# Performance work log

Hardware: AMD Instinct MI355X
Metric: run time of the kernel (lower is better)

## Reference

```python
"""Hybrid parallel-head-group backbone for a latent diffusion / flow-matching generator.

Inputs:
  x      (BATCH, SEQ, D_MODEL)      noisy latent tokens on a GRID_W-wide grid (row = t // GRID_W, col = t % GRID_W)
  c      (BATCH, D_MODEL)           per-sample conditioning vector (timestep + pooled condition)
  ctx    (BATCH, CTX_LEN, D_MODEL)  context tokens, an un-noised prefix sharing the trunk weights
  c_ctx  (D_MODEL,)                 learned constant modulation vector for context tokens
  per-layer weights stacked on a leading DEPTH axis.
Output:
  (BATCH, SEQ, D_MODEL) latent stream after DEPTH layers and a final RMSNorm.

Each layer: adaLN-modulated RMSNorm -> ONE combined input projection whose columns are split among
 three parallel token mixers (GQA with QK-RMSNorm and 2-D axial rotary; bidirectional HGRN2 gated
 linear recurrence with state expansion; chunked spatial-gating MLP) -> concat over head groups ->
 ONE output projection -> gated residual; then adaLN-modulated RMSNorm -> gated MLP with a centred
 depthwise convolution -> gated residual.
"""
import jax, jax.numpy as jnp
from jax import lax
import numpy as np

D_MODEL = 2048
BATCH = 4
SEQ = 4096
DEPTH = 4

CTX_LEN = 256
GRID_W = 64
EPS = 1e-6
F_MIN = 1e-30
N_MOD = 6

HEAD_DIM = 128
ATTN_HEADS = 8
ATTN_KV_HEADS = 2
ATTN_GROUP = ATTN_HEADS // ATTN_KV_HEADS
ATTN_Q_BLOCK = 128
ROPE_THETA = 10000.0
ATTN_Q_W = ATTN_HEADS * HEAD_DIM
ATTN_KV_W = ATTN_KV_HEADS * HEAD_DIM

HG_HEADS = 4
HG_DK = 128
HG_DV = 128
HG_CHUNK = 16
HG_K_W = HG_HEADS * HG_DK
HG_V_W = HG_HEADS * HG_DV

SG_GROUPS = 4
SG_DIM = 128
SG_CHUNK = 128
SG_W = SG_GROUPS * SG_DIM

D_MIX = ATTN_Q_W + HG_V_W + SG_W
IN_SIZES = (ATTN_Q_W, ATTN_KV_W, ATTN_KV_W, HG_K_W, HG_K_W, HG_K_W, HG_V_W, HG_V_W, SG_W, SG_W)
IN_COLS = 5120

D_FF = 5632
CONV_W = 3


def rms_norm(x, g):
    xf = x.astype(jnp.float32)
    y = xf * lax.rsqrt(jnp.mean(xf * xf, axis=-1, keepdims=True) + EPS)
    return (y * g.astype(jnp.float32)).astype(x.dtype)


def axial_rope_tables(n_tokens):
    rows = n_tokens // GRID_W
    row = jnp.repeat(jnp.arange(rows, dtype=jnp.float32), GRID_W)
    col = jnp.tile(jnp.arange(GRID_W, dtype=jnp.float32), rows)
    n_freq = HEAD_DIM // 4
    inv = ROPE_THETA ** (-jnp.arange(n_freq, dtype=jnp.float32) / n_freq)
    ang = jnp.concatenate([row[:, None] * inv, col[:, None] * inv], axis=-1)
    return jnp.cos(ang), jnp.sin(ang)


def apply_rope(x, cos, sin):
    xf = x.astype(jnp.float32).reshape(*x.shape[:-1], HEAD_DIM // 2, 2)
    x1, x2 = xf[..., 0], xf[..., 1]
    cs, sn = cos[None, :, None, :], sin[None, :, None, :]
    out = jnp.stack([x1 * cs - x2 * sn, x1 * sn + x2 * cs], axis=-1)
    return out.reshape(x.shape).astype(x.dtype)


def gqa_softmax(q, k, v):
    s = jnp.einsum('bqkgd,bskd->bkgqs', q, k).astype(jnp.float32) * (HEAD_DIM ** -0.5)
    p = jax.nn.softmax(s, axis=-1).astype(v.dtype)
    return jnp.einsum('bkgqs,bskd->bqkgd', p, v)


def latent_attention(q, k_all, v_all):
    B, T, H, Dh = q.shape
    nb = T // ATTN_Q_BLOCK
    qb = q.reshape(B, nb, ATTN_Q_BLOCK, ATTN_KV_HEADS, ATTN_GROUP, Dh).transpose(1, 0, 2, 3, 4, 5)
    o = lax.map(lambda qblk: gqa_softmax(qblk, k_all, v_all), qb)
    return o.transpose(1, 0, 2, 3, 4, 5).reshape(B, T, H * Dh)


def context_attention(q, k, v):
    B, L, H, Dh = q.shape
    o = gqa_softmax(q.reshape(B, L, ATTN_KV_HEADS, ATTN_GROUP, Dh), k, v)
    return o.reshape(B, L, H * Dh)


def hgrn_lower_bounds(lb_param):
    p = jax.nn.softmax(lb_param.astype(jnp.float32), axis=1)
    return jnp.cumsum(p, axis=1) - p[:, :1]


def hgrn2_gates(f_raw, lb):
    z = f_raw.astype(jnp.float32)
    lb = lb.reshape(HG_HEADS, HG_DK)
    f = lb + (1.0 - lb) * jax.nn.sigmoid(z)
    log_f = jnp.log(jnp.maximum(f, F_MIN))
    k = (1.0 - lb) * jax.nn.sigmoid(-z)
    return log_f, k


def gla_chunkwise(q, k, v, log_f, s0):
    B, T, H, K = q.shape
    V = v.shape[-1]
    C = HG_CHUNK
    N = T // C
    q, k, log_f = [a.reshape(B, N, C, H, K) for a in (q, k, log_f)]
    v = v.reshape(B, N, C, H, V)
    b = jnp.cumsum(log_f, axis=2)
    tri = jnp.tril(jnp.ones((C, C), dtype=bool))[None, None, :, :, None, None]
    diff = b[:, :, :, None] - b[:, :, None, :]
    decay = jnp.where(tri, jnp.exp(jnp.where(tri, diff, 0.0)), 0.0)
    scores = jnp.einsum('bnthk,bnshk,bntshk->bnhts', q, k, decay)
    o_intra = jnp.einsum('bnhts,bnshv->bnthv', scores, v)
    b_last = b[:, :, -1]
    q_dec = q * jnp.exp(b)
    k_dec = k * jnp.exp(b_last[:, :, None] - b)

    def step(S, xs):
        qd, kd, vv, dl = xs
        o = jnp.einsum('bthk,bhkv->bthv', qd, S)
        S = S * dl[..., None] + jnp.einsum('bthk,bthv->bhkv', kd, vv)
        return S, o

    xs = tuple(jnp.moveaxis(a, 1, 0) for a in (q_dec, k_dec, v, jnp.exp(b_last)))
    s_fin, o_inter = lax.scan(step, s0, xs)
    o = o_intra + jnp.moveaxis(o_inter, 0, 1)
    return o.reshape(B, T, H, V), s_fin


def hgrn2_direction(q_l, i_l, f_l, q_c, i_c, f_c, lb):
    B = q_l.shape[0]
    s0 = jnp.zeros((B, HG_HEADS, HG_DK, HG_DV), jnp.float32)
    logf_c, k_c = hgrn2_gates(f_c, lb)
    o_c, s_ctx = gla_chunkwise(q_c, k_c, i_c, logf_c, s0)
    logf_l, k_l = hgrn2_gates(f_l, lb)
    o_l, _ = gla_chunkwise(q_l, k_l, i_l, logf_l, s_ctx)
    return o_l, o_c


def spatial_gating(u, v, norm_g, w_s, b_s):
    B, T, _ = u.shape
    N = T // SG_CHUNK
    u = jax.nn.gelu(u)
    v = rms_norm(jax.nn.gelu(v).reshape(B, T, SG_GROUPS, SG_DIM), norm_g.reshape(SG_GROUPS, SG_DIM))
    v = v.reshape(B, N, SG_CHUNK, SG_GROUPS, SG_DIM)
    mixed = jnp.einsum('gts,bnsgd->bntgd', w_s, v) + b_s.T[:, :, None]
    return u * mixed.reshape(B, T, SG_W)


def conv_ffn(h, w_up, conv_w, conv_b, w_down):
    T = h.shape[1]
    up = h @ w_up
    pad = jnp.pad(up, ((0, 0), (CONV_W // 2, CONV_W // 2), (0, 0)))
    y = conv_b + sum(pad[:, j:j + T] * conv_w[j] for j in range(CONV_W))
    gate, val = jnp.split(y, 2, axis=-1)
    return (jax.nn.silu(gate) * val) @ w_down


def token_mixers(h, hc, w_in, q_g, k_g, lb_f, lb_b, hg_g, sg_g, sg_w, sg_b, cos, sin, need_ctx):
    B, T, _ = h.shape
    L = hc.shape[1]
    splits = np.cumsum(IN_SIZES)[:-1].tolist()
    (aq, ak, av, hq, hff, hfb, hi, hgt, su, sv) = jnp.split(h @ w_in, splits, axis=-1)
    (aqc, akc, avc, hqc, hffc, hfbc, hic, hgtc, suc, svc) = jnp.split(hc @ w_in, splits, axis=-1)

    q = apply_rope(rms_norm(aq.reshape(B, T, ATTN_HEADS, HEAD_DIM), q_g), cos, sin)
    k = apply_rope(rms_norm(ak.reshape(B, T, ATTN_KV_HEADS, HEAD_DIM), k_g), cos, sin)
    v = av.reshape(B, T, ATTN_KV_HEADS, HEAD_DIM)
    kc = rms_norm(akc.reshape(B, L, ATTN_KV_HEADS, HEAD_DIM), k_g)
    vc = avc.reshape(B, L, ATTN_KV_HEADS, HEAD_DIM)
    attn = latent_attention(q, jnp.concatenate([k, kc], axis=1), jnp.concatenate([v, vc], axis=1))

    def heads(a, d):
        return a.astype(jnp.float32).reshape(a.shape[0], a.shape[1], -1, d)
    flip = lambda a: jnp.flip(a, axis=1)
    q_l, i_l = jax.nn.silu(heads(hq, HG_DK)), heads(hi, HG_DV)
    q_c, i_c = jax.nn.silu(heads(hqc, HG_DK)), heads(hic, HG_DV)
    ff_l, fb_l, ff_c, fb_c = heads(hff, HG_DK), heads(hfb, HG_DK), heads(hffc, HG_DK), heads(hfbc, HG_DK)
    o_f, oc_f = hgrn2_direction(q_l, i_l, ff_l, q_c, i_c, ff_c, lb_f)
    o_b, oc_b = hgrn2_direction(flip(q_l), flip(i_l), flip(fb_l), flip(q_c), flip(i_c), flip(fb_c), lb_b)
    hg_out = (rms_norm(o_f + flip(o_b), hg_g).reshape(B, T, HG_V_W)
              * jax.nn.silu(hgt.astype(jnp.float32))).astype(h.dtype)

    sg = spatial_gating(su, sv, sg_g, sg_w, sg_b)

    mix = jnp.concatenate([attn, hg_out, sg], axis=-1)
    if not need_ctx:
        return mix, None
    qc = rms_norm(aqc.reshape(B, L, ATTN_HEADS, HEAD_DIM), q_g)
    attn_c = context_attention(qc, kc, vc)
    hg_c = (rms_norm(oc_f + flip(oc_b), hg_g).reshape(B, L, HG_V_W)
            * jax.nn.silu(hgtc.astype(jnp.float32))).astype(hc.dtype)
    sg_c = spatial_gating(suc, svc, sg_g, sg_w, sg_b)
    mix_c = jnp.concatenate([attn_c, hg_c, sg_c], axis=-1)
    return mix, mix_c


def setup_inputs(seed: int = 0) -> dict:
    key = jax.random.key(seed)
    ks = jax.random.split(key, 24)
    nrm = lambda k, shape, s: jax.random.normal(k, shape, jnp.float32) * s
    L = DEPTH
    return {
        "x": nrm(ks[0], (BATCH, SEQ, D_MODEL), 1.0),
        "c": nrm(ks[1], (BATCH, D_MODEL), 1.0),
        "ctx": nrm(ks[2], (BATCH, CTX_LEN, D_MODEL), 1.0),
        "c_ctx": nrm(ks[3], (D_MODEL,), 1.0),
        "w_ada": nrm(ks[4], (L, D_MODEL, N_MOD * D_MODEL), 0.5 * D_MODEL ** -0.5),
        "b_ada": nrm(ks[5], (L, N_MOD * D_MODEL), 0.02),
        "norm1_g": 1.0 + nrm(ks[6], (L, D_MODEL), 0.02),
        "w_in": nrm(ks[7], (L, D_MODEL, IN_COLS), D_MODEL ** -0.5),
        "q_norm_g": 1.0 + nrm(ks[8], (L, HEAD_DIM), 0.02),
        "k_norm_g": 1.0 + nrm(ks[9], (L, HEAD_DIM), 0.02),
        "hg_lower_bounds": nrm(ks[10], (2, L, HG_K_W), 0.1),
        "hg_norm_g": 1.0 + nrm(ks[11], (L, HG_DV), 0.02),
        "sg_norm_g": 1.0 + nrm(ks[12], (L, SG_W), 0.02),
        "sg_w": nrm(ks[13], (L, SG_GROUPS, SG_CHUNK, SG_CHUNK), SG_CHUNK ** -0.5),
        "sg_b": 1.0 + nrm(ks[14], (L, SG_GROUPS, SG_CHUNK), 0.02),
        "w_out": nrm(ks[15], (L, D_MIX, D_MODEL), D_MIX ** -0.5),
        "norm2_g": 1.0 + nrm(ks[16], (L, D_MODEL), 0.02),
        "w_up": nrm(ks[17], (L, D_MODEL, 2 * D_FF), D_MODEL ** -0.5),
        "conv_w": nrm(ks[18], (L, CONV_W, 2 * D_FF), CONV_W ** -0.5),
        "conv_b": nrm(ks[19], (L, 2 * D_FF), 0.02),
        "w_down": nrm(ks[20], (L, D_FF, D_MODEL), D_FF ** -0.5),
        "final_norm_g": 1.0 + nrm(ks[21], (D_MODEL,), 0.02),
    }


def reference(x, c, ctx, c_ctx, w_ada, b_ada, norm1_g, w_in, q_norm_g, k_norm_g,
              hg_lower_bounds, hg_norm_g, sg_norm_g, sg_w, sg_b, w_out,
              norm2_g, w_up, conv_w, conv_b, w_down, final_norm_g):
    B, T, _ = x.shape
    cos, sin = axial_rope_tables(T)
    lbs = hgrn_lower_bounds(hg_lower_bounds)
    silu_c = jax.nn.silu(c)
    silu_cc = jax.nn.silu(c_ctx)
    cx = ctx
    for l in range(DEPTH):
        need_ctx = l < DEPTH - 1
        mod = (silu_c @ w_ada[l] + b_ada[l]).reshape(B, N_MOD, 1, D_MODEL)
        mod_c = (silu_cc @ w_ada[l] + b_ada[l]).reshape(N_MOD, D_MODEL)

        h = rms_norm(x, norm1_g[l]) * (1.0 + mod[:, 1]) + mod[:, 0]
        hc = rms_norm(cx, norm1_g[l]) * (1.0 + mod_c[1]) + mod_c[0]
        mix, mix_c = token_mixers(h, hc, w_in[l], q_norm_g[l], k_norm_g[l], lbs[0, l], lbs[1, l],
                                  hg_norm_g[l], sg_norm_g[l], sg_w[l], sg_b[l], cos, sin, need_ctx)
        x = x + mod[:, 2] * (mix @ w_out[l])

        h2 = rms_norm(x, norm2_g[l]) * (1.0 + mod[:, 4]) + mod[:, 3]
        x = x + mod[:, 5] * conv_ffn(h2, w_up[l], conv_w[l], conv_b[l], w_down[l])

        if need_ctx:
            cx = cx + mod_c[2] * (mix_c @ w_out[l])
            hc2 = rms_norm(cx, norm2_g[l]) * (1.0 + mod_c[4]) + mod_c[3]
            cx = cx + mod_c[5] * conv_ffn(hc2, w_up[l], conv_w[l], conv_b[l], w_down[l])
    return rms_norm(x, final_norm_g)
```

## Files before the change

### kernel.hip

```cpp
#include <hip/hip_runtime.h>
#include <cstdio>
#include <cstdint>
#ifndef MK_ONE_LAUNCH
#define MK_ONE_LAUNCH 1
#endif
namespace pg8 {
#define PG8_LAS __attribute__((address_space(3)))
typedef unsigned short bf16_t;
typedef short bf16x8 __attribute__((ext_vector_type(8)));
typedef float f32x4 __attribute__((ext_vector_type(4)));
typedef unsigned u32x4 __attribute__((ext_vector_type(4)));
constexpr int BM = 256, BK = 64, HALF = 128, HTB = HALF * BK * 2  , STAGE_BYTES = 8 * HTB, NXCD = 8, WGM = 8;

__host__ __device__ __forceinline__ int lds_byte(int r, int c) { const int st = (r >> 4) * 2 + (c >> 5), rr = r & 15, cc = c & 31, ob = rr * 64 + cc * 2; return st * 1024 + (ob ^ (((ob >> 9) & 1) << 5)); }
__host__ __device__ __forceinline__ void stage_rc(int b, int& R, int& C) { const int st = b / 1024, sb = b % 1024, swz = sb ^ (((sb >> 9) & 1) << 5); R = (st >> 1) * 16 + swz / 64; C = (st & 1) * 32 + (swz % 64) / 2; }
__host__ __device__ __forceinline__ int perm32(int rho) { const int n = rho >> 4, i = rho & 15; return 8 * (i >> 2) + 4 * n + (i & 3); }

struct Unit { int pm, pn; };
struct Gemm { const bf16_t* A; const bf16_t* Bt; int M, N, K; };

struct StaticOrder {
    int nM, nN, nwg, G, c;
    __host__ __device__ void init(int M, int N, int G_, int c_) { nM = M / BM; nN = N / BM; nwg = nM * nN; G = G_; c = c_; }
    __host__ __device__ bool next(int i, Unit& u) const {
        const long L = (long)i * G + c; if (L >= nwg) return false;
        int wgid = (int)L; { const int q = nwg / NXCD, r = nwg % NXCD, xcd = wgid % NXCD, off = wgid / NXCD; wgid = (xcd < r ? xcd * (q + 1) : r * (q + 1) + (xcd - r) * q) + off; }
        const int nig = WGM * nN, gid = wgid / nig, fm = gid * WGM, gsz = (nM - fm) < WGM ? (nM - fm) : WGM;
        u.pm = fm + ((wgid % nig) % gsz); u.pn = (wgid % nig) / gsz; return true;
    }
    __device__ __forceinline__ void a_ready(const Unit&) const {}
    __device__ __forceinline__ void done(const Unit&) const {}
};

__device__ __forceinline__ unsigned cvt_pk_bf16(float lo, float hi) { unsigned r; asm volatile("v_cvt_pk_bf16_f32 %0, %1, %2" : "=v"(r) : "v"(lo), "v"(hi)); return r; }
typedef float f32x2 __attribute__((ext_vector_type(2)));
__device__ __forceinline__ f32x2 gelu_pk(f32x2 v) {
    const f32x2 av = __builtin_elementwise_abs(v), d = av * 0.2316418882f + 1.0f;
    f32x2 t; t.x = __builtin_amdgcn_rcpf(d.x); t.y = __builtin_amdgcn_rcpf(d.y);
    f32x2 q = t * 0.5307027145f + (-0.7265760135f); q = q * t + 0.7107068705f; q = q * t + (-0.142248368f); q = q * t + 0.127414796f; q = q * t;
    const f32x2 s = (v * v) * (-0.72134752044f);
    f32x2 e; e.x = __builtin_amdgcn_exp2f(s.x); e.y = __builtin_amdgcn_exp2f(s.y);
    const f32x2 m = v * (q * e), r = v - m;
    f32x2 o; o.x = v.x < 0.f ? m.x : r.x; o.y = v.y < 0.f ? m.y : r.y; return o;
}

template <int ACT  > struct EpiBf16 {
    static constexpr bool PERM = true, AFTER_DRAIN = false; static_assert(ACT == 0 || ACT == 1, "EpiBf16: ACT is 0 (none) or 1 (gelu_pk)");
    bf16_t* O; int ldc; const float* bias; int split_cols; size_t split_stride; float scale0;
    __device__ __forceinline__ void operator()(const f32x4 (&acc)[2][2][4][2], const Unit& u, int wr, int wc, int fr, int fq) const {
        const int row0 = u.pm * BM + wr * 64 + fr; int colt = u.pn * BM; bf16_t* base = O;
        float sc = 1.f; if (split_cols) { const int t = colt / split_cols; base += (size_t)t * split_stride; colt -= t * split_cols; if (t == 0) sc = scale0; }
        const int col0 = colt + wc * 32 + 8 * fq, bcol0 = u.pn * BM + wc * 32 + 8 * fq;
        f32x4 bv[2][2];
#pragma unroll
        for (int bj = 0; bj < 2; ++bj)
#pragma unroll
            for (int n = 0; n < 2; ++n) bv[bj][n] = bias ? *(const f32x4*)(bias + bcol0 + bj * HALF + 4 * n) : (f32x4){0.f, 0.f, 0.f, 0.f};
#pragma unroll
        for (int ai = 0; ai < 2; ++ai)
#pragma unroll
            for (int m = 0; m < 4; ++m) { bf16_t* rowp = base + (size_t)(row0 + ai * HALF + m * 16) * ldc + col0;
#pragma unroll
                for (int bj = 0; bj < 2; ++bj) { f32x4 v0 = acc[ai][bj][m][0] + bv[bj][0], v1 = acc[ai][bj][m][1] + bv[bj][1];
                    if (ACT == 1) { f32x2 a = gelu_pk((f32x2){v0[0], v0[1]}), b = gelu_pk((f32x2){v0[2], v0[3]}), c = gelu_pk((f32x2){v1[0], v1[1]}), d = gelu_pk((f32x2){v1[2], v1[3]});
                        v0 = (f32x4){a.x, a.y, b.x, b.y}; v1 = (f32x4){c.x, c.y, d.x, d.y}; }
                    v0 = v0 * sc; v1 = v1 * sc; u32x4 w; w.x = cvt_pk_bf16(v0[0], v0[1]); w.y = cvt_pk_bf16(v0[2], v0[3]); w.z = cvt_pk_bf16(v1[0], v1[1]); w.w = cvt_pk_bf16(v1[2], v1[3]);
                    *(u32x4*)(rowp + bj * HALF) = w; } }
    }
};
template <class Epi, class Sched, bool ALIGN_EPI = false, bool SP2 = false>
__device__ __forceinline__ void gemm_phase(PG8_LAS unsigned char* lds, const Gemm g, const Sched& S, const Epi& E) {
    int tid_l = threadIdx.x; asm volatile("" : "+v"(tid_l)); const int tid = tid_l, wid = __builtin_amdgcn_readfirstlane(tid >> 6), lane = tid & 63, wr = wid >> 2, wc = wid & 3, fr = lane & 15, fq = lane >> 4;
    const int K = g.K, nt = K / BK;
    unsigned voffA[2], voffB[2];
#pragma unroll
    for (int i = 0; i < 2; ++i) { int R, C; stage_rc(tid * 16 + i * 8192, R, C); const int Rb = Epi::PERM ? ((R & ~31) + perm32(R & 31)) : R;
        voffA[i] = (unsigned)(R * K + C) * 2u; voffB[i] = (unsigned)(Rb * K + C) * 2u; }
    const size_t kstep = (size_t)(BK * 2);
    const size_t hstep = (size_t)HALF * K * 2;
    const size_t tstep = 2 * hstep;
    const unsigned ldsw = (unsigned)wid * 1024u;
    const int aoff = lds_byte(wr * 64 + fr, fq * 8), boff = lds_byte(wc * 32 + fr, fq * 8);
#define PG8_SA(b, h) (((b) * 2 + (h)) * HTB)
#define PG8_SB(b, h) ((4 + (b) * 2 + (h)) * HTB)
#define PG8_STAGE(bufoff, gbase, voff) do { _Pragma("unroll") for (int _i = 0; _i < 2; ++_i) \
        __builtin_amdgcn_global_load_lds((const unsigned*)((const char*)(gbase) + (voff)[_i]), (PG8_LAS unsigned*)(lds + (bufoff) + ldsw + _i * 8192), 16, 0, 0); } while (0)
#define PG8_LDA(dst, b, h) do { _Pragma("unroll") for (int m = 0; m < 4; ++m) _Pragma("unroll") for (int k = 0; k < 2; ++k) dst[m][k] = *(const PG8_LAS bf16x8*)(lds + PG8_SA(b, h) + aoff + m * 2048 + k * 1024); } while (0)
#define PG8_LDB(dst, b, h) do { _Pragma("unroll") for (int n = 0; n < 2; ++n) _Pragma("unroll") for (int k = 0; k < 2; ++k) dst[n][k] = *(const PG8_LAS bf16x8*)(lds + PG8_SB(b, h) + boff + n * 2048 + k * 1024); } while (0)
#define PG8_MMA(ai, bj, At, Bt) do { __builtin_amdgcn_s_setprio(1); _Pragma("unroll") for (int m = 0; m < 4; ++m) _Pragma("unroll") for (int n = 0; n < 2; ++n) _Pragma("unroll") for (int k = 0; k < 2; ++k) \
        acc[ai][bj][m][n] = __builtin_amdgcn_mfma_f32_16x16x32_bf16(Bt[n][k], At[m][k], acc[ai][bj][m][n], 0, 0, 0); __builtin_amdgcn_s_setprio(0); } while (0)
#define PG8_WAIT_V(n) asm volatile("s_waitcnt vmcnt(" #n ")" ::: "memory")
#define PG8_WAIT_L(n) asm volatile("s_waitcnt lgkmcnt(" #n ")" ::: "memory")
#define PG8_BAR __builtin_amdgcn_s_barrier()
#define PG8_SCHED __builtin_amdgcn_sched_barrier(0)
    Unit cur, nxt; int ui = 0;
    if (!S.next(0, cur)) return;
    f32x4 acc[2][2][4][2];
#pragma unroll
    for (int a = 0; a < 2; ++a)
#pragma unroll
        for (int b = 0; b < 2; ++b)
#pragma unroll
            for (int m = 0; m < 4; ++m)
#pragma unroll
                for (int n = 0; n < 2; ++n) acc[a][b][m][n] = (f32x4){0.f, 0.f, 0.f, 0.f};
    bf16x8 At[4][2], B0[2][2], B1[2][2];
    const char* cA = (const char*)g.A + (size_t)cur.pm * tstep; const char* cB = (const char*)g.Bt + (size_t)cur.pn * tstep;
    S.a_ready(cur);
    if constexpr (SP2) {
        PG8_STAGE(PG8_SB(0, 0), cB, voffB); PG8_STAGE(PG8_SB(0, 1), cB + hstep, voffB); PG8_STAGE(PG8_SA(0, 0), cA, voffA); PG8_STAGE(PG8_SA(0, 1), cA + hstep, voffA);
        if (wr == 1) PG8_BAR;
        PG8_WAIT_V(2); PG8_BAR;
        PG8_STAGE(PG8_SB(1, 0), cB + kstep, voffB); PG8_STAGE(PG8_SA(1, 0), cA + kstep, voffA); PG8_STAGE(PG8_SB(1, 1), cB + hstep + kstep, voffB);
        PG8_WAIT_V(6); PG8_BAR;
    } else {
        PG8_STAGE(PG8_SB(0, 0), cB, voffB); PG8_STAGE(PG8_SA(0, 0), cA, voffA); PG8_STAGE(PG8_SB(0, 1), cB + hstep, voffB); PG8_STAGE(PG8_SA(0, 1), cA + hstep, voffA);
        if (wr == 1) PG8_BAR;
        PG8_WAIT_V(4); PG8_BAR;
        PG8_STAGE(PG8_SB(1, 0), cB + kstep, voffB); PG8_STAGE(PG8_SA(1, 0), cA + kstep, voffA); PG8_STAGE(PG8_SB(1, 1), cB + hstep + kstep, voffB);
        PG8_WAIT_V(6); PG8_BAR;
    }
    for (;;) {
        const bool has_next = S.next(ui + 1, nxt);
        const char* nA = has_next ? (const char*)g.A + (size_t)nxt.pm * tstep : cA; const char* nB = has_next ? (const char*)g.Bt + (size_t)nxt.pn * tstep : cB;
        for (int t = 0; t < nt; t += 2) {
            const bool last = (t == nt - 2);
            const char* a1 = cA + (size_t)(t + 1) * kstep;
            const char* a2 = last ? nA : cA + (size_t)(t + 2) * kstep; const char* b2 = last ? nB : cB + (size_t)(t + 2) * kstep;
            const char* a3 = a2 + kstep; const char* b3 = b2 + kstep;
            if (last && has_next) S.a_ready(nxt);
            if constexpr (SP2) {
            PG8_LDB(B0, 0, 0); PG8_LDB(B1, 0, 1); PG8_SCHED; PG8_LDA(At, 0, 0); PG8_STAGE(PG8_SA(1, 1), a1 + hstep, voffA);
            PG8_WAIT_V(8); PG8_WAIT_L(0); PG8_BAR; PG8_MMA(0, 0, At, B0); PG8_MMA(0, 1, At, B1); PG8_BAR; PG8_SCHED;
            PG8_LDA(At, 0, 1); PG8_STAGE(PG8_SB(0, 0), b2, voffB); PG8_STAGE(PG8_SB(0, 1), b2 + hstep, voffB); PG8_STAGE(PG8_SA(0, 0), a2, voffA);
            PG8_WAIT_V(8); PG8_WAIT_L(0); PG8_BAR; PG8_MMA(1, 0, At, B0); PG8_MMA(1, 1, At, B1); PG8_BAR; PG8_SCHED;
            PG8_LDB(B0, 1, 0); PG8_LDB(B1, 1, 1); PG8_SCHED; PG8_LDA(At, 1, 0); PG8_STAGE(PG8_SA(0, 1), a2 + hstep, voffA);
            PG8_WAIT_V(8); PG8_WAIT_L(0); PG8_BAR; PG8_MMA(0, 0, At, B0); PG8_MMA(0, 1, At, B1); PG8_BAR; PG8_SCHED;
            PG8_LDA(At, 1, 1); PG8_STAGE(PG8_SB(1, 0), b3, voffB); PG8_STAGE(PG8_SB(1, 1), b3 + hstep, voffB); PG8_STAGE(PG8_SA(1, 0), a3, voffA);
            PG8_WAIT_V(8); PG8_WAIT_L(0); PG8_BAR; PG8_MMA(1, 0, At, B0); PG8_MMA(1, 1, At, B1); PG8_BAR; PG8_SCHED;
            } else {
            PG8_LDB(B0, 0, 0); PG8_SCHED; PG8_LDA(At, 0, 0); PG8_STAGE(PG8_SA(1, 1), a1 + hstep, voffA);
            PG8_WAIT_L(8); PG8_BAR; PG8_WAIT_L(0); PG8_MMA(0, 0, At, B0); PG8_BAR; PG8_SCHED;
            PG8_LDB(B1, 0, 1); PG8_STAGE(PG8_SB(0, 0), b2, voffB);
            PG8_BAR; PG8_WAIT_L(0); PG8_MMA(0, 1, At, B1); PG8_BAR;
            PG8_LDA(At, 0, 1); PG8_STAGE(PG8_SA(0, 0), a2, voffA);
            PG8_BAR; PG8_WAIT_L(0); PG8_MMA(1, 0, At, B0); PG8_BAR; PG8_SCHED;
            PG8_STAGE(PG8_SB(0, 1), b2 + hstep, voffB);
            PG8_WAIT_V(6); PG8_BAR; PG8_MMA(1, 1, At, B1); PG8_BAR;
            PG8_LDB(B0, 1, 0); PG8_SCHED; PG8_LDA(At, 1, 0); PG8_STAGE(PG8_SA(0, 1), a2 + hstep, voffA);
            PG8_WAIT_L(8); PG8_BAR; PG8_WAIT_L(0); PG8_MMA(0, 0, At, B0); PG8_BAR; PG8_SCHED;
            PG8_LDB(B1, 1, 1); PG8_STAGE(PG8_SB(1, 0), b3, voffB);
            PG8_BAR; PG8_WAIT_L(0); PG8_MMA(0, 1, At, B1); PG8_BAR;
            PG8_LDA(At, 1, 1); PG8_STAGE(PG8_SA(1, 0), a3, voffA);
            PG8_BAR; PG8_WAIT_L(0); PG8_MMA(1, 0, At, B0); PG8_BAR; PG8_SCHED;
            PG8_STAGE(PG8_SB(1, 1), b3 + hstep, voffB);
            PG8_WAIT_V(6); PG8_BAR; PG8_MMA(1, 1, At, B1); PG8_BAR;
            }
        }
        if constexpr (ALIGN_EPI) { if (wr == 0) PG8_BAR; }
        if constexpr (!Epi::AFTER_DRAIN) { E(acc, cur, wr, wc, fr, fq); S.done(cur); }
        if (!has_next) break;
#pragma unroll
        for (int a = 0; a < 2; ++a)
#pragma unroll
            for (int b = 0; b < 2; ++b)
#pragma unroll
                for (int m = 0; m < 4; ++m)
#pragma unroll
                    for (int n = 0; n < 2; ++n) acc[a][b][m][n] = (f32x4){0.f, 0.f, 0.f, 0.f};
        cur = nxt; cA = nA; cB = nB; ++ui;
        if constexpr (ALIGN_EPI) { if (wr == 1) PG8_BAR; }
    }
    PG8_WAIT_V(0);
    if constexpr (!ALIGN_EPI) { if (wr == 0) PG8_BAR; }
    PG8_BAR;
    if constexpr (Epi::AFTER_DRAIN) { E.fused(acc, cur, wr, wc, fr, fq, lds, wid, lane); S.done(cur); }
#undef PG8_SA
#undef PG8_SB
#undef PG8_STAGE
#undef PG8_LDA
#undef PG8_LDB
#undef PG8_MMA
#undef PG8_WAIT_V
#undef PG8_WAIT_L
#undef PG8_BAR
#undef PG8_SCHED
}
}
constexpr int DM = 2048, NB = 4, SEQ = 4096, CTXL = 256, DEPTH = 4;
constexpr int TB = SEQ + CTXL;
constexpr int R = NB * TB;
constexpr int INC = 5120, DFF = 5632, UPC = 2 * DFF, NMODC = 6 * DM;
constexpr int C_AQ = 0, C_AK = 1024, C_AV = 1280, C_HQ = 1536, C_HFF = 2048, C_HFB = 2560, C_HI = 3072, C_HGT = 3584, C_SU = 4096, C_SV = 4608;
constexpr float EPS = 1e-6f;
constexpr int NWAVES = 8, NTHR = 512;
constexpr int NPHASE = 3 + 9 * DEPTH;

constexpr size_t MiB = 1u << 20;
constexpr size_t WS_CTL = 0, CTL_ZERO_BYTES = 4 * MiB;
constexpr size_t WS_MOD = 3 * MiB;
constexpr size_t WS_MISC = 1146 * MiB;
constexpr size_t WS_W = 4 * MiB, W_LAYER = 94 * MiB, W_IN = 0, W_OUT = 20 * MiB, W_UP = 28 * MiB, W_DN = 72 * MiB;
constexpr size_t WS_X = 380 * MiB;
constexpr size_t WS_H = 516 * MiB;
constexpr size_t WS_PROJ = 584 * MiB;
constexpr size_t WS_QN = 754 * MiB;
constexpr size_t WS_KN = 788 * MiB;
constexpr size_t WS_MIX = 797 * MiB;
constexpr size_t WS_HS = 865 * MiB;
constexpr size_t WS_HD = 897 * MiB;
constexpr size_t WS_HO = 898 * MiB;
constexpr size_t WS_UP = 584 * MiB;
constexpr size_t WS_ACT = 958 * MiB;
constexpr size_t WS_SWIN = 1 * MiB;
constexpr size_t WS_SWUP = WS_SWIN + 512 * 1024;
constexpr size_t WS_GS = 1145 * MiB;
constexpr size_t WS_END = 1147 * MiB;
constexpr size_t WS_RS = 65536;
static_assert(WS_RS + (size_t)2 * DEPTH * R * 4 <= WS_SWIN && WS_SWIN + (size_t)DEPTH * 5 * INC * 4 <= WS_SWUP && WS_SWUP + (size_t)DEPTH * 5 * UPC * 4 <= WS_MOD && WS_MOD + (size_t)DEPTH * 5 * NMODC * 4 <= CTL_ZERO_BYTES && WS_GS + (size_t)DEPTH * 2 * 5 * DM * 4 <= WS_MISC && WS_MISC + 65536 <= WS_END && WS_MOD + (size_t)DEPTH * 5 * NMODC * 4 <= WS_W, "ws map 4");
static_assert(WS_HO + (size_t)2 * R * 512 * 4 <= 966 * MiB && WS_UP + (size_t)R * UPC * 2 <= WS_ACT && WS_ACT + (size_t)R * DFF * 2 <= WS_GS, "ws map");
static_assert(WS_PROJ + (size_t)R * INC * 2 <= WS_QN && WS_QN + (size_t)R * 1024 * 2 <= WS_KN && WS_KN + (size_t)R * 256 * 2 <= WS_MIX && WS_MIX + (size_t)R * DM * 2 <= WS_HS, "ws map 2");
static_assert(WS_X + (size_t)R * DM * 4 <= WS_H && WS_H + (size_t)R * DM * 2 <= WS_PROJ && WS_W + DEPTH * W_LAYER <= WS_X, "ws map 3");
constexpr int CW_BAR = 4096;
constexpr int CW_Q0 = 64;

constexpr int RING_BYTES = 131072, LDSCTL_OFF = RING_BYTES, MISC_OFF = LDSCTL_OFF + 320, LDS_BYTES = 147456;

#define GAS __attribute__((address_space(1)))
#define LAS __attribute__((address_space(3)))
typedef unsigned short bf16;
typedef float v4f __attribute__((ext_vector_type(4)));
typedef unsigned v4u __attribute__((ext_vector_type(4)));
typedef unsigned v2u __attribute__((ext_vector_type(2)));
typedef float v2f __attribute__((ext_vector_type(2)));
typedef GAS unsigned gu32;
#define AS4 __attribute__((address_space(4)))
typedef const AS4 unsigned char* kptr_t;
#define LDS_WAIT() asm volatile("s_waitcnt lgkmcnt(0)" ::: "memory")
__device__ __forceinline__ float bf2f(unsigned u) { return __uint_as_float(u << 16); }
__device__ __forceinline__ unsigned f2bf(float f) { unsigned u = __float_as_uint(f); return (u + 0x7fffu + ((u >> 16) & 1u)) >> 16; }
__device__ __forceinline__ unsigned pk2(float lo, float hi) { return f2bf(lo) | (f2bf(hi) << 16); }
__device__ __forceinline__ unsigned cvtpk_rne(float lo, float hi) { unsigned r; asm volatile("v_cvt_pk_bf16_f32 %0, %1, %2" : "=v"(r) : "v"(lo), "v"(hi)); return r; }
__device__ __forceinline__ float dpp_f(float v, const int ctrl_unused) { return v; }
#define DPP_ADD(v, ctrl) ((v) + __builtin_bit_cast(float, __builtin_amdgcn_update_dpp(0, __builtin_bit_cast(int, (v)), (ctrl), 0xf, 0xf, false)))
__device__ __forceinline__ float wave_sum(float v) {
    v = DPP_ADD(v, 0xB1);
    v = DPP_ADD(v, 0x4E);
    v = DPP_ADD(v, 0x141);
    v = DPP_ADD(v, 0x140);
    { auto rr = __builtin_amdgcn_permlane16_swap(__float_as_uint(v), __float_as_uint(v), false, false); v = __uint_as_float(rr[0]) + __uint_as_float(rr[1]); }
    { auto rr = __builtin_amdgcn_permlane32_swap(__float_as_uint(v), __float_as_uint(v), false, false); v = __uint_as_float(rr[0]) + __uint_as_float(rr[1]); }
    return v;
}
__device__ __forceinline__ float sigm(float z) { return __builtin_amdgcn_rcpf(1.f + __expf(-z)); }
__device__ __forceinline__ float silu_f(float z) { return z * sigm(z); }
__device__ __forceinline__ float gelu_tanh(float x) {
    const float u = 0.7978845608028654f * (x + 0.044715f * x * x * x);
    const float th = 1.f - 2.f * __builtin_amdgcn_rcpf(1.f + __expf(2.f * u));
    return 0.5f * x * (1.f + th);
}
__device__ __forceinline__ v4f mfma4(float a, float b, v4f c) { return __builtin_amdgcn_mfma_f32_16x16x4f32(a, b, c, 0, 0, 0); }

#define XB_TMO      128
#define XB_XCNT(j)  (256  + 64 * (j))
#define XB_XSUB(j)  (1280 + 64 * (j))
#define XB_XGEN(j)  (2304 + 64 * (j))
#define XB_TOP      3328
#define XB_TOPGEN   3392
#define XCD_BAR_WORDS 3456
#define XB_SPIN_CAP (1u << 18)
__device__ __forceinline__ unsigned xb_ld(unsigned* p)              { return __hip_atomic_load(p, __ATOMIC_RELAXED, __HIP_MEMORY_SCOPE_AGENT); }
__device__ __forceinline__ unsigned xb_add(unsigned* p, unsigned v) { return __hip_atomic_fetch_add(p, v, __ATOMIC_RELAXED, __HIP_MEMORY_SCOPE_AGENT); }
__device__ __forceinline__ unsigned xb_xcc_id() { return (unsigned)__builtin_amdgcn_s_getreg((3 << 11) | 20) & 0xFu; }
#define XB_SPIN(cond, bar) do { unsigned _sp = 0; while (cond) { __builtin_amdgcn_s_sleep(1); \
    if ((++_sp & 255u) == 0u) { if (xb_ld(&(bar)[XB_TMO])) break; if (_sp > XB_SPIN_CAP) { atomicAdd(&(bar)[XB_TMO], 1u); break; } } } } while (0)
struct XcdBarrier { unsigned* bar; unsigned x; volatile LAS unsigned* st; };
__device__ __forceinline__ XcdBarrier xcd_barrier_post(unsigned* bar, volatile LAS unsigned* st) {
    XcdBarrier b; b.bar = bar; b.x = xb_xcc_id(); b.st = st;
    if (threadIdx.x == 0) (void)xb_add(&bar[XB_XCNT(b.x)], 1u);
    return b;
}
__device__ __forceinline__ void xcd_barrier_complete(unsigned* bar, unsigned x, unsigned& nloc, unsigned& nx) {
    const unsigned G = gridDim.x * gridDim.y * gridDim.z;
    unsigned sum, cnt, mine, sp = 0u;
    for (;;) {
        sum = 0u; cnt = 0u; mine = 0u;
#pragma unroll
        for (unsigned j = 0; j < 16; ++j) { const unsigned c = xb_ld(&bar[XB_XCNT(j)]); sum += c; cnt += (c > 0u) ? 1u : 0u; mine = (j == x) ? c : mine; }
        if (sum == G) break;
        __builtin_amdgcn_s_sleep(1);
        if ((++sp & 255u) == 0u) { if (xb_ld(&bar[XB_TMO])) break; if (sp > XB_SPIN_CAP) { atomicAdd(&bar[XB_TMO], 1u); break; } }
    }
    nloc = mine > 0u ? mine : 1u; nx = cnt > 0u ? cnt : 1u;
}
__device__ __forceinline__ void xcd_barrier(const XcdBarrier& b) {
    asm volatile("s_waitcnt vmcnt(0)" ::: "memory");
    __syncthreads();
    if (threadIdx.x == 0) {
        unsigned* bar = b.bar;
        __builtin_amdgcn_s_waitcnt(0);
        unsigned nloc = b.st[0], nx = b.st[1];
        if (nloc == 0u) { xcd_barrier_complete(bar, b.x, nloc, nx); b.st[0] = nloc; b.st[1] = nx; }
        const unsigned old = xb_add(&bar[XB_XSUB(b.x)], 1u);
        const unsigned gen = old / nloc;
        if (old + 1u == (gen + 1u) * nloc) {
            __builtin_amdgcn_fence(__ATOMIC_RELEASE, "agent");
            asm volatile("s_waitcnt vmcnt(0)" ::: "memory");
            const unsigned og = xb_add(&bar[XB_TOP], 1u);
            const unsigned tg = og / nx;
            if (og + 1u == (tg + 1u) * nx) xb_add(&bar[XB_TOPGEN], 1u);
            else XB_SPIN(xb_ld(&bar[XB_TOPGEN]) == tg, bar);
            __builtin_amdgcn_fence(__ATOMIC_ACQUIRE, "agent");
            xb_add(&bar[XB_XGEN(b.x)], 1u);
            asm volatile("s_waitcnt vmcnt(0)" ::: "memory");
        } else {
            XB_SPIN(xb_ld(&bar[XB_XGEN(b.x)]) == gen, bar);
            __builtin_amdgcn_fence(__ATOMIC_ACQUIRE, "agent");
            asm volatile("s_waitcnt vmcnt(0)" ::: "memory");
        }
    }
    __syncthreads();
}

struct TileOrder : pg8::StaticOrder {
    bool skip;
    __device__ void init2(int N, int G_, int c_, bool skip_) { skip = skip_; init(skip_ ? NB * SEQ : R, N, G_, c_); }
    __device__ bool next(int i, pg8::Unit& u) const { if (!pg8::StaticOrder::next(i, u)) return false; if (skip) u.pm += u.pm >> 4; return true; }
};
__device__ __forceinline__ unsigned cvt_pk2(float lo, float hi) { unsigned r; asm volatile("v_cvt_pk_bf16_f32 %0, %1, %2" : "=v"(r) : "v"(lo), "v"(hi)); return r; }
template <bool MAKE_H>
struct EpiResGate {
    static constexpr bool PERM = false, AFTER_DRAIN = false;
    float* X; const float* mod_l; int jg; bf16* H; const float* gs; float* rs;
    const float* xin; const float* cin;
    __device__ __forceinline__ void operator()(const pg8::f32x4 (&acc)[2][2][4][2], const pg8::Unit& u, int wr, int wc, int fr, int fq) const {
        const int b = u.pm / 17, jt = u.pm - b * 17, mrow = (jt == 16 ? 4 : b);
        const float* gp = mod_l + (size_t)mrow * NMODC + (size_t)jg * DM;
        const float* gsp = gs + (size_t)mrow * DM;
        const int col0 = u.pn * 256 + wc * 32 + 4 * fq;
        pg8::f32x4 gv[2][2];
#pragma unroll
        for (int bj = 0; bj < 2; ++bj)
#pragma unroll
            for (int n = 0; n < 2; ++n) gv[bj][n] = *(const pg8::f32x4*)(gp + col0 + bj * 128 + n * 16);
#pragma unroll
        for (int ai = 0; ai < 2; ++ai)
#pragma unroll
            for (int m = 0; m < 4; ++m) { const int row = u.pm * 256 + ai * 128 + wr * 64 + m * 16 + fr; const size_t off = (size_t)row * DM + col0; float ss = 0.f;
                const float* src = xin ? (jt == 16 ? cin + ((size_t)b * CTXL + (row - u.pm * 256)) * DM : xin + ((size_t)b * SEQ + jt * 256 + (row - u.pm * 256)) * DM) + col0 : X + off;
#pragma unroll
                for (int bj = 0; bj < 2; ++bj)
#pragma unroll
                    for (int n = 0; n < 2; ++n) { pg8::f32x4* p = (pg8::f32x4*)(X + off + bj * 128 + n * 16); const pg8::f32x4 xn = *(const pg8::f32x4*)(src + bj * 128 + n * 16) + gv[bj][n] * acc[ai][bj][m][n]; *p = xn;
                        if (MAKE_H) { ss += (xn[0] * xn[0] + xn[1] * xn[1]) + (xn[2] * xn[2] + xn[3] * xn[3]);
                            const pg8::f32x4 hv = xn * *(const pg8::f32x4*)(gsp + col0 + bj * 128 + n * 16);
                            v2u w; w.x = cvt_pk2(hv[0], hv[1]); w.y = cvt_pk2(hv[2], hv[3]); *(v2u*)(H + off + bj * 128 + n * 16) = w; } }
                if (MAKE_H) { ss += __shfl_xor(ss, 16); ss += __shfl_xor(ss, 32); if (fq == 0) unsafeAtomicAdd(rs + row, ss); }
                if (m & 1) asm volatile("" ::: "memory"); }
    }
};
struct EpiBf16N {
    static constexpr bool PERM = true, AFTER_DRAIN = false;
    bf16* O; int ldc; const float* rs; const float* sw;
    __device__ __forceinline__ void operator()(const pg8::f32x4 (&acc)[2][2][4][2], const pg8::Unit& u, int wr, int wc, int fr, int fq) const {
        const int b = u.pm / 17, jt = u.pm - b * 17, mrow = (jt == 16 ? 4 : b);
        const int row0 = u.pm * 256 + wr * 64 + fr, col0 = u.pn * 256 + wc * 32 + 8 * fq;
        const float* swp = sw + (size_t)mrow * ldc + col0;
        pg8::f32x4 bv[2][2];
#pragma unroll
        for (int bj = 0; bj < 2; ++bj)
#pragma unroll
            for (int n = 0; n < 2; ++n) bv[bj][n] = *(const pg8::f32x4*)(swp + bj * 128 + 4 * n);
#pragma unroll
        for (int ai = 0; ai < 2; ++ai)
#pragma unroll
            for (int m = 0; m < 4; ++m) { const int row = row0 + ai * 128 + m * 16; const float rstd = 1.0f / sqrtf(rs[row] * (1.f / DM) + EPS);
                bf16* rowp = O + (size_t)row * ldc + col0;
#pragma unroll
                for (int bj = 0; bj < 2; ++bj) { const pg8::f32x4 v0 = acc[ai][bj][m][0] * rstd + bv[bj][0], v1 = acc[ai][bj][m][1] * rstd + bv[bj][1];
                    pg8::u32x4 w; w.x = cvt_pk2(v0[0], v0[1]); w.y = cvt_pk2(v0[2], v0[3]); w.z = cvt_pk2(v1[0], v1[1]); w.w = cvt_pk2(v1[2], v1[3]);
                    *(pg8::u32x4*)(rowp + bj * 128) = w; } }
    }
};

namespace att {
using bf16x8 = __attribute__((ext_vector_type(8))) short;
using s16x4  = __attribute__((ext_vector_type(4))) short;
using f32x16 = __attribute__((ext_vector_type(16))) float;
using u32x4  = __attribute__((ext_vector_type(4))) unsigned;
constexpr int   D = 128, NW = 8, QBLK = 32, KVBLK = 64;
constexpr float SCALE = 0.088388347648318440f;
constexpr float THR = 8.f;
constexpr int LDQ = 1024, LDK = 256, LDV = INC, LDO = DM;
constexpr size_t SHM_V = KVBLK * D * 2, SHM_K = KVBLK * D * 2, SHM_ATTN = 2 * SHM_V + 2 * SHM_K + NW * 64 * 4;
#define KSWZ(row, colB) ((row) * 256 + ((colB) ^ (((row) & 7) << 4)))
#define SBAR() __builtin_amdgcn_sched_barrier(0)
__device__ __forceinline__ int crow(int r, int hi) { return (r & 3) + 8 * (r >> 2) + 4 * hi; }
__device__ __forceinline__ unsigned cvtpk(float lo, float hi) { unsigned r; asm volatile("v_cvt_pk_bf16_f32 %0, %1, %2" : "=v"(r) : "v"(lo), "v"(hi)); return r; }
__device__ __forceinline__ void partialSM(f32x16& p0, f32x16& p1, float& m_reg, float& mn, float& alpha) {
  constexpr float C = SCALE * 1.4426950408889634f;
  float pmax = p0[0]; for (int r = 1; r < 16; ++r) pmax = fmaxf(pmax, p0[r]); for (int r = 0; r < 16; ++r) pmax = fmaxf(pmax, p1[r]);
  { auto rr = __builtin_amdgcn_permlane32_swap(__float_as_uint(pmax), __float_as_uint(pmax), false, false);
    pmax = fmaxf(__uint_as_float(rr[0]), __uint_as_float(rr[1])); }
  if (__builtin_expect(__all(pmax - m_reg <= THR / SCALE), 1)) { mn = m_reg; alpha = 1.f; }
  else { mn = fmaxf(m_reg, pmax); alpha = __builtin_amdgcn_exp2f((m_reg - mn) * C); m_reg = mn; }
  float mnC = -mn * C;
  for (int r = 0; r < 16; ++r) p0[r] = fmaf(p0[r], C, mnC); for (int r = 0; r < 16; ++r) p1[r] = fmaf(p1[r], C, mnC);
  for (int r = 0; r < 16; ++r) p0[r] = __builtin_amdgcn_exp2f(p0[r]);
}
__device__ __forceinline__ void finishSM(f32x16& p0, f32x16& p1, float alpha, float& l_reg, bf16x8& pa0, bf16x8& pa1, bf16x8& pa2, bf16x8& pa3) {
  for (int r = 0; r < 16; ++r) p1[r] = __builtin_amdgcn_exp2f(p1[r]);
  float ps = 0; for (int r = 0; r < 16; ++r) ps += p0[r]; for (int r = 0; r < 16; ++r) ps += p1[r];
  { auto rr = __builtin_amdgcn_permlane32_swap(__float_as_uint(ps), __float_as_uint(ps), false, false);
    ps = __uint_as_float(rr[0]) + __uint_as_float(rr[1]); }
  l_reg = l_reg * alpha + ps;
#define PK4(P, BASE, OUT) do { unsigned a0 = cvtpk(P[BASE + 0], P[BASE + 1]), a1 = cvtpk(P[BASE + 2], P[BASE + 3]);   \
    unsigned b0 = cvtpk(P[BASE + 4], P[BASE + 5]), b1 = cvtpk(P[BASE + 6], P[BASE + 7]);                              \
    auto r0 = __builtin_amdgcn_permlane32_swap(a0, b0, false, false); auto r1 = __builtin_amdgcn_permlane32_swap(a1, b1, false, false); \
    u32x4 w = {r0[0], r1[0], r0[1], r1[1]}; OUT = *reinterpret_cast<bf16x8*>(&w); } while (0)
  PK4(p0, 0, pa0); PK4(p0, 8, pa1); PK4(p1, 0, pa2); PK4(p1, 8, pa3);
#undef PK4
}
__device__ __forceinline__ void qkt(f32x16& p0, f32x16& p1, const bf16* Ks, const bf16x8* qr, int r32, int hi) {
  p0 = f32x16{}; p1 = f32x16{};
  for (int d0 = 0; d0 < 8; ++d0) { int cb = (d0 * 16 + hi * 8) * 2;
    bf16x8 b0 = *reinterpret_cast<const bf16x8*>((const char*)Ks + KSWZ(r32, cb));
    bf16x8 b1 = *reinterpret_cast<const bf16x8*>((const char*)Ks + KSWZ(32 + r32, cb));
    p0 = __builtin_amdgcn_mfma_f32_32x32x16_bf16(b0, qr[d0], p0, 0, 0, 0);
    p1 = __builtin_amdgcn_mfma_f32_32x32x16_bf16(b1, qr[d0], p1, 0, 0, 0); }
}
__device__ __forceinline__ int v_st(int k, int c) { const int kk = (k & ~0xC) | ((k & 4) << 1) | ((k & 8) >> 1); return ((kk >> 3) * 4 + (c >> 5)) * 512 + ((kk & 7) * 32 + (c & 31)) * 2; }
__device__ __forceinline__ int v_rd_base(int lane) { return ((lane & 3) << 3) | (((lane >> 2) & 3) << 6) | (((lane >> 4) & 1) << 5) | (((lane >> 5) & 1) << 8); }
constexpr int v_rd_off(int d0, int ks, int half) { return d0 * 512 + ks * 4096 + half * 2048; }
template <int OFF> __device__ __forceinline__ s16x4 tr_read(int vb) {
  s16x4 r; asm volatile("ds_read_b64_tr_b16 %0, %1 offset:%2" : "=&v"(r) : "v"(vb), "i"(OFF) : "memory"); return r;
}
template <int D0> __device__ __forceinline__ void pv_one(f32x16& od, int vb, bf16x8 pa0, bf16x8 pa1, bf16x8 pa2, bf16x8 pa3) {
  const s16x4 l0 = tr_read<v_rd_off(D0, 0, 0)>(vb), h0 = tr_read<v_rd_off(D0, 0, 1)>(vb), l1 = tr_read<v_rd_off(D0, 1, 0)>(vb), h1 = tr_read<v_rd_off(D0, 1, 1)>(vb);
  const s16x4 l2 = tr_read<v_rd_off(D0, 2, 0)>(vb), h2 = tr_read<v_rd_off(D0, 2, 1)>(vb), l3 = tr_read<v_rd_off(D0, 3, 0)>(vb), h3 = tr_read<v_rd_off(D0, 3, 1)>(vb);
  asm volatile("s_waitcnt lgkmcnt(0)" ::: "memory"); SBAR();
#define PK(L, H) (bf16x8){L[0], L[1], L[2], L[3], H[0], H[1], H[2], H[3]}
  od = __builtin_amdgcn_mfma_f32_32x32x16_bf16(pa0, PK(l0, h0), od, 0, 0, 0);
  od = __builtin_amdgcn_mfma_f32_32x32x16_bf16(pa1, PK(l1, h1), od, 0, 0, 0);
  od = __builtin_amdgcn_mfma_f32_32x32x16_bf16(pa2, PK(l2, h2), od, 0, 0, 0);
  od = __builtin_amdgcn_mfma_f32_32x32x16_bf16(pa3, PK(l3, h3), od, 0, 0, 0);
#undef PK
}
__device__ __forceinline__ void pv_d0(f32x16* o, int vb, bf16x8 pa0, bf16x8 pa1, bf16x8 pa2, bf16x8 pa3) {
  pv_one<0>(o[0], vb, pa0, pa1, pa2, pa3); pv_one<1>(o[1], vb, pa0, pa1, pa2, pa3); pv_one<2>(o[2], vb, pa0, pa1, pa2, pa3); pv_one<3>(o[3], vb, pa0, pa1, pa2, pa3);
}
__device__ __forceinline__ void attn_dense_body(const bf16* __restrict__ Qb, const bf16* __restrict__ Kh, const bf16* __restrict__ Vh,
                                                bf16* __restrict__ Ob, int seq, char* lds) {
  int tid_l = threadIdx.x; asm volatile("" : "+v"(tid_l)); const int tid = tid_l, wid = tid >> 6, lane = tid & 63, r32 = lane & 31, hi = lane >> 5;
  bf16* V_lds = (bf16*)lds; bf16* K_lds = (bf16*)(lds + 2 * SHM_V);
  float* ws = (float*)(lds + 2 * SHM_V + 2 * SHM_K) + wid * 64; float* li_l = ws; float* al_l = ws + 32;
  float m_reg = -1e30f, l_reg = 0; f32x16 o[4] = {}; bf16x8 qr[8];
  const bf16* Qw = Qb + (long)(wid * QBLK + r32) * LDQ + hi * 8;
#pragma unroll
  for (int d0 = 0; d0 < 8; ++d0) qr[d0] = *reinterpret_cast<const bf16x8*>(Qw + d0 * 16);
  const int sr = tid >> 4, sc = (tid & 15) * 8, vst0 = v_st(sr, sc), vst1 = v_st(32 + sr, sc);
  const int vb0 = (int)(uintptr_t)V_lds + v_rd_base(lane);
  struct { bf16x8 vs0, vs1, ks0, ks1; } sr_[2];
#define SLOAD(i, k0) do { sr_[i].vs0 = *reinterpret_cast<const bf16x8*>(&Vh[(long)((k0) + sr) * LDV + sc]); sr_[i].vs1 = *reinterpret_cast<const bf16x8*>(&Vh[(long)((k0) + 32 + sr) * LDV + sc]); \
    sr_[i].ks0 = *reinterpret_cast<const bf16x8*>(&Kh[(long)((k0) + sr) * LDK + sc]); sr_[i].ks1 = *reinterpret_cast<const bf16x8*>(&Kh[(long)((k0) + 32 + sr) * LDK + sc]); } while (0)
#define SWRITE(b, i) do { *(bf16x8*)((char*)V_lds + (b) * SHM_V + vst0) = sr_[i].vs0;          \
    *(bf16x8*)((char*)V_lds + (b) * SHM_V + vst1) = sr_[i].vs1; int kc = sc * 2;               \
    *(bf16x8*)((char*)K_lds + (b) * SHM_K + KSWZ(sr, kc)) = sr_[i].ks0;                       \
    *(bf16x8*)((char*)K_lds + (b) * SHM_K + KSWZ(32 + sr, kc)) = sr_[i].ks1; } while (0)
#define SWAIT() asm volatile("s_waitcnt vmcnt(4)" ::: "memory")
#define RESC(a) do { if (__any((a) < 1.f)) { if (hi == 0) al_l[r32] = (a); asm volatile("s_waitcnt lgkmcnt(0)" ::: "memory"); \
    for (int d = 0; d < 4; ++d) for (int r = 0; r < 16; ++r) o[d][r] *= al_l[crow(r, hi)]; } } while (0)
  f32x16 pA0, pA1, pB0, pB1; float mnA, mnB, alA, alB; bf16x8 pa0, pa1, pa2, pa3; const int NT = seq / KVBLK;
  constexpr int SE = 0, SO = 1;
  SLOAD(SE, 0); asm volatile("s_waitcnt vmcnt(0)" ::: "memory"); SWRITE(0, SE); __syncthreads();
  qkt(pA0, pA1, K_lds, qr, r32, hi); partialSM(pA0, pA1, m_reg, mnA, alA);
  SLOAD(SO, KVBLK); if (2 < NT) SLOAD(SE, 2 * KVBLK);
  SWAIT(); SWRITE(1, SO); __syncthreads();
  for (int j = 1; j + 1 < NT; j += 2) {
    SBAR(); qkt(pB0, pB1, (bf16*)((char*)K_lds + SHM_K), qr, r32, hi);
    finishSM(pA0, pA1, alA, l_reg, pa0, pa1, pa2, pa3); SBAR();
    SLOAD(SO, (j + 2) * KVBLK); SBAR();
    pv_d0(o, vb0, pa0, pa1, pa2, pa3); partialSM(pB0, pB1, m_reg, mnB, alB);
    __syncthreads(); SWAIT(); SWRITE(0, SE);
    RESC(alB); __syncthreads();
    SBAR(); qkt(pA0, pA1, K_lds, qr, r32, hi);
    finishSM(pB0, pB1, alB, l_reg, pa0, pa1, pa2, pa3); SBAR();
    if (j + 3 < NT) SLOAD(SE, (j + 3) * KVBLK); SBAR();
    pv_d0(o, vb0 + (int)SHM_V, pa0, pa1, pa2, pa3); partialSM(pA0, pA1, m_reg, mnA, alA);
    __syncthreads(); SWAIT(); SWRITE(1, SO);
    RESC(alA); __syncthreads();
  }
  SBAR(); qkt(pB0, pB1, (bf16*)((char*)K_lds + SHM_K), qr, r32, hi);
  finishSM(pA0, pA1, alA, l_reg, pa0, pa1, pa2, pa3); SBAR();
  pv_d0(o, vb0, pa0, pa1, pa2, pa3); partialSM(pB0, pB1, m_reg, mnB, alB);
  __syncthreads(); RESC(alB);
  finishSM(pB0, pB1, alB, l_reg, pa0, pa1, pa2, pa3); SBAR();
  pv_d0(o, vb0 + (int)SHM_V, pa0, pa1, pa2, pa3);
  if (hi == 0) li_l[r32] = l_reg; asm volatile("s_waitcnt lgkmcnt(0)" ::: "memory");
  float rli[16];
#pragma unroll
  for (int r = 0; r < 16; ++r) rli[r] = __builtin_amdgcn_rcpf(li_l[crow(r, hi)]);
  bf16* Ow = Ob + (long)(wid * QBLK) * LDO;
#pragma unroll
  for (int r = 0; r < 16; ++r) { int orow = crow(r, hi);
    for (int d0 = 0; d0 < 4; ++d0) Ow[(long)orow * LDO + d0 * 32 + r32] = (bf16)f2bf(o[d0][r] * rli[r]); }
  __syncthreads();
#undef SLOAD
#undef SWRITE
#undef SWAIT
#undef RESC
}
}

struct Args { const float* in[22]; float* out; unsigned char* ws; int ph_lo, ph_hi; };
enum { I_X = 0, I_C, I_CTX, I_CCTX, I_WADA, I_BADA, I_N1G, I_WIN, I_QG, I_KG, I_LBP, I_HGG, I_SGG, I_SGW, I_SGB, I_WOUT, I_N2G, I_WUP, I_CW, I_CB, I_WDN, I_FNG };

__device__ __forceinline__ void p0_mod(const float* cin, const float* ccin, const float* wada, const float* bada, LAS unsigned char* lds, float* MOD, int tid, int lane, int wave, int bx, int G) {
    LAS float* sc = (LAS float*)lds;
    LAS float* red = (LAS float*)(lds + 40960);
    for (int i = tid; i < 5 * DM; i += NTHR) { const int r = i >> 11, k = i & 2047; const float v = r < 4 ? cin[r * DM + k] : ccin[k]; sc[i] = silu_f(v); }
    __syncthreads();
    for (int it = bx; it < 768; it += G) {
        const int cb = it >> 2, kq = it & 3, l = cb / 48, n0 = (cb % 48) * 256, kbase = 512 * kq + 64 * wave;
        const float* wp = wada + ((size_t)l * DM + kbase) * NMODC + n0 + 4 * lane;
        v4f acc[5];
#pragma unroll
        for (int r = 0; r < 5; ++r) acc[r] = (v4f){0.f, 0.f, 0.f, 0.f};
#pragma unroll 16
        for (int k = 0; k < 64; ++k) {
            const v4f w = *(const v4f*)(wp + (size_t)k * NMODC);
#pragma unroll
            for (int r = 0; r < 5; ++r) { const float s = sc[r * DM + kbase + k]; acc[r] += w * s; }
        }
#pragma unroll
        for (int r = 0; r < 5; ++r) *(LAS v4f*)(red + (wave * 5 + r) * 256 + 4 * lane) = acc[r];
        __syncthreads();
        for (int o = tid; o < 1280; o += NTHR) { const int r = o >> 8, ci = o & 255; float s = (kq == 0) ? bada[l * NMODC + n0 + ci] : 0.f;
#pragma unroll
            for (int w = 0; w < 8; ++w) s += red[(w * 5 + r) * 256 + ci];
            unsafeAtomicAdd(MOD + (size_t)(l * 5 + r) * NMODC + n0 + ci, s); }
        __syncthreads();
    }
}
template <bool SWACC>
__device__ __forceinline__ void p0_transpose_item(const float* W, int K, int N, bf16* WT, LAS float* scr, int item, int lane, float* sw, const float* sh) {
    const int nblk = N / 32, kb = item / nblk, nb = item % nblk, k0 = 64 * kb, n0 = 32 * nb;
#pragma unroll 8
    for (int i = 0; i < 32; ++i) { const int kk = 2 * i + (lane >> 5); scr[kk * 33 + (lane & 31)] = W[(size_t)(k0 + kk) * N + n0 + (lane & 31)]; }
    LDS_WAIT(); asm volatile("" ::: "memory");
    const int c = lane & 7;
#pragma unroll
    for (int j = 0; j < 4; ++j) { const int n = (lane >> 3) + 8 * j; const LAS float* s = scr + (8 * c) * 33 + n;
        v4u o; o.x = pk2(s[0 * 33], s[1 * 33]); o.y = pk2(s[2 * 33], s[3 * 33]); o.z = pk2(s[4 * 33], s[5 * 33]); o.w = pk2(s[6 * 33], s[7 * 33]);
        *(GAS v4u*)(WT + (size_t)(n0 + n) * K + k0 + 8 * c) = o; }
    if (SWACC) {
        const int n = lane & 31, kh = lane >> 5; float s5[5] = {0.f, 0.f, 0.f, 0.f, 0.f};
        const float* shp = sh + k0 + 32 * kh; const LAS float* tp = scr + (32 * kh) * 33 + n;
#pragma unroll
        for (int q = 0; q < 8; ++q) { const float w0 = tp[(4 * q) * 33], w1 = tp[(4 * q + 1) * 33], w2 = tp[(4 * q + 2) * 33], w3 = tp[(4 * q + 3) * 33];
#pragma unroll
            for (int r = 0; r < 5; ++r) { const v4f s = *(const v4f*)(shp + (size_t)r * NMODC + 4 * q); s5[r] += (s.x * w0 + s.y * w1) + (s.z * w2 + s.w * w3); } }
#pragma unroll
        for (int r = 0; r < 5; ++r) { s5[r] += __shfl_xor(s5[r], 32); if (lane < 32) unsafeAtomicAdd(sw + (size_t)r * N + n0 + n, s5[r]); }
    }
    LDS_WAIT(); asm volatile("" ::: "memory");
}
constexpr int CI_IN = (DM / 64) * (INC / 32), CI_OUT = (DM / 64) * (DM / 32), CI_UP = (DM / 64) * (UPC / 32), CI_DN = (DFF / 64) * (DM / 32);
template <int SEL>
__device__ __forceinline__ void convert_item(int l, int r, kptr_t kp, unsigned char* ws, LAS float* scr, int lane);
template <int SEL> constexpr int convert_count() { return ((SEL & 1) ? CI_IN : 0) + ((SEL & 2) ? CI_OUT : 0) + ((SEL & 4) ? CI_UP : 0) + ((SEL & 8) ? CI_DN : 0); }
__device__ __forceinline__ void norm_phase(const float* X, bf16* H, const float* g, const float* mod_l, int jshift, int jscale, bool skip_ctx, int gw, int NGW, int lane) {
    for (int m = gw; m < R; m += NGW) {
        const int b = m / TB, t = m - b * TB; const bool isc = t >= SEQ; if (isc && skip_ctx) continue;
        const float* mrow = mod_l + (size_t)(isc ? 4 : b) * NMODC;
        const v4f* xr = (const v4f*)(X + (size_t)m * DM) + lane;
        v4f v[8]; float ss = 0.f;
#pragma unroll
        for (int j = 0; j < 8; ++j) { v[j] = xr[64 * j]; ss += (v[j].x * v[j].x + v[j].y * v[j].y) + (v[j].z * v[j].z + v[j].w * v[j].w); }
        const float rstd = 1.0f / sqrtf(wave_sum(ss) * (1.f / DM) + EPS);
#pragma unroll
        for (int j = 0; j < 8; ++j) { const int c = 4 * lane + 256 * j;
            const v4f gg = *(const v4f*)(g + c), sh = *(const v4f*)(mrow + jshift * DM + c), sc = *(const v4f*)(mrow + jscale * DM + c);
            const v4f y = v[j] * rstd * gg * (1.f + sc) + sh;
            v2u w; w.x = pk2(y.x, y.y); w.y = pk2(y.z, y.w);
            *(v2u*)(H + (size_t)m * DM + c) = w; }
    }
}
__device__ __forceinline__ void qknorm_phase(const bf16* PROJ, bf16* QN, bf16* KN, const float* qg, const float* kg, const float* rcos, const float* rsin, int gw, int NGW, int lane) {
    const float qg0 = qg[2 * lane], qg1 = qg[2 * lane + 1], kg0 = kg[2 * lane], kg1 = kg[2 * lane + 1];
#pragma unroll 1
    for (int m0 = 4 * gw; m0 < R; m0 += 4 * NGW) {
        unsigned w2[4][10];
#pragma unroll
        for (int rr = 0; rr < 4; ++rr)
#pragma unroll
            for (int hh = 0; hh < 10; ++hh) w2[rr][hh] = *(const unsigned*)(PROJ + (size_t)(m0 + rr) * INC + hh * 128 + 2 * lane);
#pragma unroll
        for (int rr = 0; rr < 4; ++rr) {
            const int m = m0 + rr, b = m / TB, t = m - b * TB; const bool lat = t < SEQ;
            float cs = 1.f, sn = 0.f;
            if (lat) { const int pos = (lane < 32) ? (t >> 6) : (t & 63); cs = rcos[pos * 32 + (lane & 31)]; sn = rsin[pos * 32 + (lane & 31)]; }
#pragma unroll
            for (int hh = 0; hh < 10; ++hh) {
                const float x1 = bf2f(w2[rr][hh] & 0xffffu), x2 = bf2f(w2[rr][hh] >> 16);
                const float rstd = __builtin_amdgcn_rsqf(wave_sum(x1 * x1 + x2 * x2) * (1.f / 128.f) + EPS);
                const float y1 = x1 * rstd * (hh < 8 ? qg0 : kg0), y2 = x2 * rstd * (hh < 8 ? qg1 : kg1);
                const float o1 = y1 * cs - y2 * sn, o2 = y1 * sn + y2 * cs;
                bf16* dst = hh < 8 ? QN + (size_t)m * 1024 + hh * 128 + 2 * lane : KN + (size_t)m * 256 + (hh - 8) * 128 + 2 * lane;
                *(unsigned*)dst = cvtpk_rne(o1, o2);
            }
        }
    }
}
typedef short hbf16x8 __attribute__((ext_vector_type(8)));
__device__ __forceinline__ v4f mfma_bf(v4u a, v4u b, v4f c) { return __builtin_amdgcn_mfma_f32_16x16x32_bf16(__builtin_bit_cast(hbf16x8, a), __builtin_bit_cast(hbf16x8, b), c, 0, 0, 0); }
__device__ __forceinline__ unsigned cvtpk_hw(float lo, float hi) { unsigned r; asm volatile("v_cvt_pk_bf16_f32 %0, %1, %2" : "=v"(r) : "v"(lo), "v"(hi)); return r; }
constexpr int SG_PB = 272;
__device__ __forceinline__ void sg_unit(int b, int n, int g, int l, const bf16* PROJ, bf16* MIX, const float* sgg, const float* sgw, const float* sgb, LAS unsigned char* Vt, int tid, int lane, int wave) {
    const int row0 = b * TB + n * 128, c4 = lane >> 4, l15 = lane & 15;
    v4u wf[4];
    {   const float* W = sgw + ((size_t)(l * 4 + g) * 128 + 16 * wave + l15) * 128 + 8 * c4;
#pragma unroll
        for (int ks = 0; ks < 4; ++ks) { const v4f a0 = *(const v4f*)(W + 32 * ks), a1 = *(const v4f*)(W + 32 * ks + 4);
            wf[ks].x = cvtpk_hw(a0.x, a0.y); wf[ks].y = cvtpk_hw(a0.z, a0.w); wf[ks].z = cvtpk_hw(a1.x, a1.y); wf[ks].w = cvtpk_hw(a1.z, a1.w); } }
    const size_t orow = (size_t)(row0 + 16 * wave + l15);
    v2u uraw[8];
#pragma unroll
    for (int dt = 0; dt < 8; ++dt) uraw[dt] = *(const v2u*)(PROJ + orow * INC + C_SU + g * 128 + 16 * dt + 4 * c4);
    const float bsv = sgb[(l * 4 + g) * 128 + 16 * wave + l15];
    {
        const int s = tid >> 2, q = tid & 3;
        const v4u* src = (const v4u*)(PROJ + (size_t)(row0 + s) * INC + C_SV + g * 128 + 32 * q);
        float ge[32]; float ss = 0.f;
#pragma unroll
        for (int i = 0; i < 4; ++i) { const v4u w = src[i];
#pragma unroll
            for (int e = 0; e < 4; ++e) { const float a0 = gelu_tanh(bf2f(w[e] & 0xffffu)), a1 = gelu_tanh(bf2f(w[e] >> 16)); ge[8 * i + 2 * e] = a0; ge[8 * i + 2 * e + 1] = a1; ss += a0 * a0 + a1 * a1; } }
        ss += __shfl_xor(ss, 1); ss += __shfl_xor(ss, 2);
        const float rstd = 1.0f / sqrtf(ss * (1.f / 128.f) + EPS);
        const float* gp = sgg + g * 128 + 32 * q;
#pragma unroll
        for (int i = 0; i < 32; ++i) *(LAS bf16*)(Vt + (32 * q + i) * SG_PB + 2 * s) = (bf16)(cvtpk_hw(ge[i] * rstd * gp[i], 0.f) & 0xffffu);
    }
    __syncthreads();
#pragma unroll
    for (int dt = 0; dt < 8; ++dt) {
        v4f acc = (v4f){0.f, 0.f, 0.f, 0.f};
#pragma unroll
        for (int ks = 0; ks < 4; ++ks) acc = mfma_bf(*(const LAS v4u*)(Vt + (16 * dt + l15) * SG_PB + (32 * ks + 8 * c4) * 2), wf[ks], acc);
        const float u0 = gelu_tanh(bf2f(uraw[dt].x & 0xffffu)), u1 = gelu_tanh(bf2f(uraw[dt].x >> 16)), u2 = gelu_tanh(bf2f(uraw[dt].y & 0xffffu)), u3 = gelu_tanh(bf2f(uraw[dt].y >> 16));
        v2u o; o.x = cvtpk_hw(u0 * (acc[0] + bsv), u1 * (acc[1] + bsv)); o.y = cvtpk_hw(u2 * (acc[2] + bsv), u3 * (acc[3] + bsv));
        *(v2u*)(MIX + orow * DM + 1536 + g * 128 + 16 * dt + 4 * c4) = o;
    }
    __syncthreads();
}

__device__ __forceinline__ int hg_row(int b, int dir, int P) {
    if (P < CTXL) return b * TB + SEQ + (dir ? CTXL - 1 - P : P);
    const int t = P - CTXL; return b * TB + (dir ? SEQ - 1 - t : t);
}
constexpr int NCH = 136, SCH = 17, NSC = NCH / SCH;
constexpr size_t WS_QF = 966 * MiB, WS_KF = 1000 * MiB, WS_VF = 1034 * MiB, WS_PF = 1068 * MiB, WS_DF = 1077 * MiB;
static_assert(WS_DF + (size_t)32 * NCH * 512 <= WS_GS, "fragment buffers inside the mixer-half scratch");
constexpr int PL_DD = 53248  , PL_T = 0, PL_QF = 4096, PL_KF = PL_QF + 8192, PL_VF = PL_KF + 8192, PL_PF = PL_VF + 8192, PL_QP = PL_PF + 2048, PL_KP1 = PL_QP + 8704, PL_KP0 = PL_KP1 + 8704;

__device__ __forceinline__ unsigned bf1(float x) { return cvtpk_hw(x, 0.f) & 0xffffu; }
__device__ __forceinline__ void hgrn_pre(int l, const bf16* PROJ, const float* LBS, unsigned char* QF, unsigned char* KF, unsigned char* VF, unsigned char* PF, float* DF, float* HS, float* HD,
                                         LAS unsigned char* L, int bx, int G, int tid, int lane, int wave) {
    const int kp = lane, jj = wave, c4 = lane >> 4, l15 = lane & 15;
    constexpr float LOG2E = 1.4426950408889634f, CLAMP2 = 115.f;
    LAS v2f* T = (LAS v2f*)(L + PL_T);
    unsigned zr[4], qr[4], vr[4];
#define PRE_LOAD(it_) do { const int ch_ = (it_) / NCH, ci_ = (it_) - ch_ * NCH, dir_ = ch_ & 1, bh_ = ch_ >> 1, h_ = bh_ & 3; \
        const bf16* pr_ = PROJ + (size_t)hg_row(bh_ >> 2, dir_, 32 * ci_ + 4 * jj) * INC + h_ * 128 + 2 * kp; const long st_ = dir_ ? -(long)INC : (long)INC; const int cf_ = dir_ ? C_HFB : C_HFF; \
        _Pragma("unroll") for (int i = 0; i < 4; ++i) { zr[i] = *(const unsigned*)(pr_ + cf_); qr[i] = *(const unsigned*)(pr_ + C_HQ); vr[i] = *(const unsigned*)(pr_ + C_HI); pr_ += st_; } } while (0)
#pragma unroll 1
    for (int s = bx; s < 32 * NSC; s += G) {
    v4f acc[8], dprod[8];
#pragma unroll
    for (int kt = 0; kt < 8; ++kt) { acc[kt] = (v4f){0.f, 0.f, 0.f, 0.f}; dprod[kt] = (v4f){1.f, 1.f, 1.f, 1.f}; }
    const int it0 = (s >> 3) * NCH + (s & 7) * SCH;
    PRE_LOAD(it0);
#pragma unroll 1
    for (int it = it0; it < it0 + SCH; ++it) {
        const int chain = it / NCH;
        const int dir = chain & 1, h = (chain >> 1) & 3;
        const v2f lb2 = *(const v2f*)(LBS + (dir * DEPTH + l) * 512 + h * 128 + 2 * kp);
        float cs[2][4], kk[2][4], qq[2][4];
#pragma unroll
        for (int i = 0; i < 4; ++i)
#pragma unroll
            for (int e = 0; e < 2; ++e) {
                float z = bf2f(e ? zr[i] >> 16 : zr[i] & 0xffffu); z = fminf(fmaxf(z, -40.f), 40.f);
                const float q = bf2f(e ? qr[i] >> 16 : qr[i] & 0xffffu);
                qq[e][i] = q * __builtin_amdgcn_rcpf(1.f + __builtin_amdgcn_exp2f(-q * LOG2E));
                const float lb = e ? lb2.y : lb2.x, oml = 1.f - lb;
                const float ez = __builtin_amdgcn_exp2f(-z * LOG2E), sg = __builtin_amdgcn_rcpf(1.f + ez);
                cs[e][i] = __builtin_amdgcn_logf(fmaxf(lb + oml * sg, 1e-30f)); kk[e][i] = oml * ez * sg;
            }
        v2u vfa, vfb;
        vfa.x = (vr[0] & 0xffffu) | (vr[1] << 16); vfa.y = (vr[2] & 0xffffu) | (vr[3] << 16);
        vfb.x = (vr[0] >> 16) | (vr[1] & 0xffff0000u); vfb.y = (vr[2] >> 16) | (vr[3] & 0xffff0000u);
        if (it + 1 < it0 + SCH) PRE_LOAD(it + 1);
#pragma unroll
        for (int e = 0; e < 2; ++e)
#pragma unroll
            for (int i = 1; i < 4; ++i) cs[e][i] += cs[e][i - 1];
        T[jj * 64 + kp] = (v2f){cs[0][3], cs[1][3]};
        __syncthreads();
        v2f pre = (v2f){0.f, 0.f}, bend = pre, b15 = pre;
#pragma unroll
        for (int w = 0; w < 8; ++w) { const v2f t = T[w * 64 + kp]; bend += t; if (w < 4) b15 += t; if (w < jj) pre += t; }
        LAS unsigned char* qfp = L + PL_QF + (((jj >> 2) * 4 + (kp >> 4)) * 64 + ((kp >> 1) & 3) * 16 + 4 * (jj & 3)) * 16 + (4 * ((kp >> 3) & 1) + 2 * (kp & 1)) * 2;
        LAS unsigned char* qpp = L + PL_QP + (4 * jj) * 272 + 4 * kp;
        float kh[2][4];
#pragma unroll
        for (int i = 0; i < 4; ++i) {
            float qt[2], qp[2], kp1[2], kp0[2];
#pragma unroll
            for (int e = 0; e < 2; ++e) {
                const float bi = (e ? pre.y : pre.x) + cs[e][i], be = e ? bend.y : bend.x, bm = e ? b15.y : b15.x;
                qt[e] = qq[e][i] * __builtin_amdgcn_exp2f(bi);
                kh[e][i] = kk[e][i] * __builtin_amdgcn_exp2f(be - bi);
                qp[e] = (jj < 4) ? qt[e] : qq[e][i] * __builtin_amdgcn_exp2f(bi - bm);
                kp1[e] = kk[e][i] * __builtin_amdgcn_exp2f(fminf(bm - bi, CLAMP2));
                kp0[e] = (jj < 4) ? kk[e][i] * __builtin_amdgcn_exp2f(fminf(-bi, CLAMP2)) : 0.f;
            }
            *(LAS unsigned*)(qfp + i * 16) = cvtpk_hw(qt[0], qt[1]);
            *(LAS unsigned*)(qpp + i * 272) = cvtpk_hw(qp[0], qp[1]);
            *(LAS unsigned*)(qpp + (PL_KP1 - PL_QP) + i * 272) = cvtpk_hw(kp1[0], kp1[1]);
            if (jj < 4) *(LAS unsigned*)(qpp + (PL_KP0 - PL_QP) + i * 272) = cvtpk_hw(kp0[0], kp0[1]);
        }
        {
            const int ka = 2 * kp, fo = ((ka >> 4) * 64 + (jj >> 1) * 16 + (ka & 15)) * 16 + 8 * (jj & 1);
            v2u w0, w1; w0.x = cvtpk_hw(kh[0][0], kh[0][1]); w0.y = cvtpk_hw(kh[0][2], kh[0][3]); w1.x = cvtpk_hw(kh[1][0], kh[1][1]); w1.y = cvtpk_hw(kh[1][2], kh[1][3]);
            *(LAS v2u*)(L + PL_KF + fo) = w0; *(LAS v2u*)(L + PL_KF + fo + 16) = w1;
            *(LAS v2u*)(L + PL_VF + fo) = vfa; *(LAS v2u*)(L + PL_VF + fo + 16) = vfb; }
        if (jj == 0) { const v2f dd = (v2f){__builtin_amdgcn_exp2f(bend.x), __builtin_amdgcn_exp2f(bend.y)}; *(v2f*)(DF + (size_t)it * 128 + 2 * kp) = dd; *(LAS v2f*)(L + PL_DD + 8 * kp) = dd; }
        __syncthreads();
        if (wave < 3) {
            const LAS unsigned char* qa = L + PL_QP + ((wave == 0 ? 0 : 16) + l15) * 272 + c4 * 16;
            const LAS unsigned char* kb = (wave == 0 ? L + PL_KP0 + l15 * 272 : L + PL_KP1 + ((wave == 2 ? 16 : 0) + l15) * 272) + c4 * 16;
            v4f p = (v4f){0.f, 0.f, 0.f, 0.f};
#pragma unroll
            for (int s = 0; s < 4; ++s) p = mfma_bf(*(const LAS v4u*)(qa + s * 64), *(const LAS v4u*)(kb + s * 64), p);
            const int mt = wave == 0 ? 0 : 1, sidx = (wave == 2 ? 16 : 0) + l15;
#pragma unroll
            for (int r = 0; r < 4; ++r) { const int tl = 4 * c4 + r; const float v = (wave == 1 || l15 <= tl) ? p[r] : 0.f;
                *(LAS bf16*)(L + PL_PF + (mt * 64 + (sidx >> 3) * 16 + tl) * 16 + (sidx & 7) * 2) = (bf16)bf1(v); }
        } else if (wave == 3) {
            if (lane < 32) { unsigned zz; asm volatile("v_mov_b32 %0, 0" : "=v"(zz)); *(LAS v4u*)(L + PL_PF + (32 + lane) * 16) = (v4u){zz, zz, zz, zz}; }
        }
        __syncthreads();
        if ((s & 7) < NSC - 1) {
            const v4u vfr = *(const LAS v4u*)(L + PL_VF + (wave * 64 + lane) * 16);
#pragma unroll
            for (int kt = 0; kt < 8; ++kt) { const v4f d = *(const LAS v4f*)(L + PL_DD + (16 * kt + 4 * c4) * 4);
                acc[kt] = acc[kt] * d; acc[kt] = mfma_bf(*(const LAS v4u*)(L + PL_KF + (kt * 64 + lane) * 16), vfr, acc[kt]); dprod[kt] = dprod[kt] * d; }
        }
        *(v4u*)(QF + (size_t)it * 8192 + tid * 16) = *(const LAS v4u*)(L + PL_QF + tid * 16);
        *(v4u*)(KF + (size_t)it * 8192 + tid * 16) = *(const LAS v4u*)(L + PL_KF + tid * 16);
        *(v4u*)(VF + (size_t)it * 8192 + tid * 16) = *(const LAS v4u*)(L + PL_VF + tid * 16);
        if (tid < 128) *(v4u*)(PF + (size_t)it * 2048 + tid * 16) = *(const LAS v4u*)(L + PL_PF + tid * 16);
    }
    if ((s & 7) < NSC - 1) {
        float* slot = HS + (size_t)s * 16384;
#pragma unroll
        for (int kt = 0; kt < 8; ++kt)
#pragma unroll
            for (int r = 0; r < 4; ++r) slot[(16 * kt + 4 * c4 + r) * 128 + 16 * wave + l15] = acc[kt][r];
        if (wave == 0 && l15 == 0) {
#pragma unroll
            for (int kt = 0; kt < 8; ++kt) *(v4f*)(HD + (size_t)s * 128 + 16 * kt + 4 * c4) = dprod[kt];
        }
    }
    __syncthreads();
    }
#undef PRE_LOAD
}
constexpr int HU_Q = 0, HU_K = 8192, HU_P = 16384, HU_D = 18432, HU_SLOT = 18944;
template <bool WITH_OUT>
__device__ __forceinline__ void hgrn_unit2(int chain, int sc, const unsigned char* QF, const unsigned char* KF, const unsigned char* VF, const unsigned char* PF, const float* DF,
                                           float* HS, float* HD, float* HO, LAS unsigned char* L, int tid, int lane, int wave) {
    const int dir = chain & 1, bh = chain >> 1, b = bh >> 2, h = bh & 3, c4 = lane >> 4, l15 = lane & 15;
    v4f acc[8], dprod[8];
    const size_t item0 = (size_t)chain * NCH + sc * SCH;
    v4u rq, rk, rp, rd;
#define HU_LOAD(it_) do { if (WITH_OUT) rq = *(const v4u*)(QF + (it_) * 8192 + tid * 16); rk = *(const v4u*)(KF + (it_) * 8192 + tid * 16); \
        if (WITH_OUT && tid < 128) rp = *(const v4u*)(PF + (it_) * 2048 + tid * 16); if (tid < 32) rd = *(const v4u*)((const unsigned char*)DF + (it_) * 512 + tid * 16); } while (0)
#define HU_WRITE(s_) do { LAS unsigned char* sl_ = L + (s_) * HU_SLOT; if (WITH_OUT) *(LAS v4u*)(sl_ + HU_Q + tid * 16) = rq; *(LAS v4u*)(sl_ + HU_K + tid * 16) = rk; \
        if (WITH_OUT && tid < 128) *(LAS v4u*)(sl_ + HU_P + tid * 16) = rp; if (tid < 32) *(LAS v4u*)(sl_ + HU_D + tid * 16) = rd; } while (0)
    HU_LOAD(item0);
    v4u vf = ((const v4u*)(VF + item0 * 8192))[wave * 64 + lane];
    if (WITH_OUT && sc > 0) {
        const float* slot = HS + (size_t)(chain * NSC + sc - 1) * 16384;
#pragma unroll
        for (int kt = 0; kt < 8; ++kt)
#pragma unroll
            for (int r = 0; r < 4; ++r) acc[kt][r] = slot[(16 * kt + 4 * c4 + r) * 128 + 16 * wave + l15];
    } else {
#pragma unroll
        for (int kt = 0; kt < 8; ++kt) acc[kt] = (v4f){0.f, 0.f, 0.f, 0.f};
    }
#pragma unroll
    for (int kt = 0; kt < 8; ++kt) dprod[kt] = (v4f){1.f, 1.f, 1.f, 1.f};
    HU_WRITE(0);
    __syncthreads();
#pragma unroll 1
    for (int step = 0; step < SCH; ++step) {
        const LAS unsigned char* sl = L + (step & 1) * HU_SLOT;
        v4u vfn = vf;
        if (step < SCH - 1) { HU_LOAD(item0 + step + 1); vfn = ((const v4u*)(VF + (item0 + step + 1) * 8192))[wave * 64 + lane]; }
        if (WITH_OUT) {
            v4u sb[4];
#pragma unroll
            for (int ks = 0; ks < 4; ++ks) { sb[ks].x = cvtpk_hw(acc[2 * ks][0], acc[2 * ks][1]); sb[ks].y = cvtpk_hw(acc[2 * ks][2], acc[2 * ks][3]);
                sb[ks].z = cvtpk_hw(acc[2 * ks + 1][0], acc[2 * ks + 1][1]); sb[ks].w = cvtpk_hw(acc[2 * ks + 1][2], acc[2 * ks + 1][3]); }
#pragma unroll
            for (int mt = 0; mt < 2; ++mt) {
                v4f o = (v4f){0.f, 0.f, 0.f, 0.f};
#pragma unroll
                for (int ks = 0; ks < 4; ++ks) o = mfma_bf(*(const LAS v4u*)(sl + HU_Q + ((mt * 4 + ks) * 64 + lane) * 16), sb[ks], o);
                o = mfma_bf(*(const LAS v4u*)(sl + HU_P + (mt * 64 + lane) * 16), vf, o);
#pragma unroll
                for (int r = 0; r < 4; ++r) { const int row = hg_row(b, dir, 32 * (sc * SCH + step) + 16 * mt + 4 * c4 + r);
                    HO[((size_t)dir * R + row) * 512 + h * 128 + 16 * wave + l15] = o[r]; }
            }
        }
#pragma unroll
        for (int kt = 0; kt < 8; ++kt) { const v4f d = *(const LAS v4f*)(sl + HU_D + (16 * kt + 4 * c4) * 4);
            acc[kt] = acc[kt] * d; acc[kt] = mfma_bf(*(const LAS v4u*)(sl + HU_K + (kt * 64 + lane) * 16), vf, acc[kt]); if (!WITH_OUT) dprod[kt] = dprod[kt] * d; }
        if (step < SCH - 1) HU_WRITE((step + 1) & 1);
        vf = vfn;
        __syncthreads();
    }
#undef HU_LOAD
#undef HU_WRITE
    if (!WITH_OUT) {
        float* slot = HS + (size_t)(chain * NSC + sc) * 16384;
#pragma unroll
        for (int kt = 0; kt < 8; ++kt)
#pragma unroll
            for (int r = 0; r < 4; ++r) slot[(16 * kt + 4 * c4 + r) * 128 + 16 * wave + l15] = acc[kt][r];
        if (wave == 0 && l15 == 0) {
#pragma unroll
            for (int kt = 0; kt < 8; ++kt) *(v4f*)(HD + (chain * NSC + sc) * 128 + 16 * kt + 4 * c4) = dprod[kt];
        }
    }
}
__device__ __forceinline__ void hgrn_scan(float* HS, const float* HD, int gtid, int NT) {
    for (int e = gtid; e < 32 * 4096; e += NT) {
        const int chain = e >> 12, q4 = e & 4095, k = q4 >> 5;
        v4f* p = (v4f*)(HS + (size_t)chain * NSC * 16384) + q4; const float* dp = HD + chain * NSC * 128 + k;
        v4f tmp[NSC - 1]; float dd[NSC - 1];
#pragma unroll
        for (int s = 0; s < NSC - 1; ++s) { tmp[s] = p[(size_t)s * 4096]; dd[s] = dp[s * 128]; }
        v4f st = (v4f){0.f, 0.f, 0.f, 0.f};
#pragma unroll
        for (int s = 0; s < NSC - 1; ++s) { st = st * dd[s] + tmp[s]; p[(size_t)s * 4096] = st; }
    }
}
__device__ __forceinline__ void hg_combine(const float* HO, const bf16* PROJ, bf16* MIX, const float* hgg, bool skip_ctx, int gw, int NGW, int lane) {
    const float g0 = hgg[2 * lane], g1 = hgg[2 * lane + 1];
#pragma unroll 1
    for (int m0 = 4 * gw; m0 < R; m0 += 4 * NGW) {
        const int b = m0 / TB, t = m0 - b * TB; if (t >= SEQ && skip_ctx) continue;
        v2f a[4][4], c[4][4]; unsigned w2[4][4];
#pragma unroll
        for (int rr = 0; rr < 4; ++rr)
#pragma unroll
            for (int h = 0; h < 4; ++h) { const float* p0 = HO + (size_t)(m0 + rr) * 512 + h * 128 + 2 * lane;
                a[rr][h] = *(const v2f*)p0; c[rr][h] = *(const v2f*)(p0 + (size_t)R * 512);
                w2[rr][h] = *(const unsigned*)(PROJ + (size_t)(m0 + rr) * INC + C_HGT + h * 128 + 2 * lane); }
#pragma unroll
        for (int rr = 0; rr < 4; ++rr)
#pragma unroll
            for (int h = 0; h < 4; ++h) {
                const float o0 = a[rr][h].x + c[rr][h].x, o1 = a[rr][h].y + c[rr][h].y;
                const float rstd = __builtin_amdgcn_rsqf(wave_sum(o0 * o0 + o1 * o1) * (1.f / 128.f) + EPS);
                const float y0 = o0 * rstd * g0 * silu_f(bf2f(w2[rr][h] & 0xffffu)), y1 = o1 * rstd * g1 * silu_f(bf2f(w2[rr][h] >> 16));
                *(unsigned*)(MIX + (size_t)(m0 + rr) * DM + 1024 + h * 128 + 2 * lane) = cvtpk_rne(y0, y1);
            }
    }
}
__device__ __forceinline__ void conv_act_phase(const bf16* UP, bf16* ACT, const float* cw, const float* cb, bool skip_ctx, int gtid, int NT) {
    constexpr int NOCT = DFF / 8, NSTRIP = R / 32;
    for (int it = gtid; it < NSTRIP * NOCT; it += NT) {
        const int strip = it / NOCT, oc = it - strip * NOCT, wi = strip % (TB / 32), c0 = oc * 8;
        if (skip_ctx && wi >= SEQ / 32) continue;
        const bool seg_start = (wi == 0 || wi == SEQ / 32), seg_end = (wi == SEQ / 32 - 1 || wi == TB / 32 - 1);
        float w[2][3][8], bb[2][8];
#pragma unroll
        for (int hlf = 0; hlf < 2; ++hlf) {
#pragma unroll
            for (int jj = 0; jj < 3; ++jj) { const v4f a0 = *(const v4f*)(cw + (size_t)jj * UPC + hlf * DFF + c0), a1 = *(const v4f*)(cw + (size_t)jj * UPC + hlf * DFF + c0 + 4);
                w[hlf][jj][0] = a0.x; w[hlf][jj][1] = a0.y; w[hlf][jj][2] = a0.z; w[hlf][jj][3] = a0.w; w[hlf][jj][4] = a1.x; w[hlf][jj][5] = a1.y; w[hlf][jj][6] = a1.z; w[hlf][jj][7] = a1.w; }
            const v4f b0 = *(const v4f*)(cb + hlf * DFF + c0), b1 = *(const v4f*)(cb + hlf * DFF + c0 + 4);
            bb[hlf][0] = b0.x; bb[hlf][1] = b0.y; bb[hlf][2] = b0.z; bb[hlf][3] = b0.w; bb[hlf][4] = b1.x; bb[hlf][5] = b1.y; bb[hlf][6] = b1.z; bb[hlf][7] = b1.w;
        }
        const size_t r0 = (size_t)strip * 32;
        v4u pg = (v4u){0u, 0u, 0u, 0u}, pv = pg, cg, cvv, ng, nv;
        if (!seg_start) { pg = *(const v4u*)(UP + (r0 - 1) * UPC + c0); pv = *(const v4u*)(UP + (r0 - 1) * UPC + DFF + c0); }
        cg = *(const v4u*)(UP + r0 * UPC + c0); cvv = *(const v4u*)(UP + r0 * UPC + DFF + c0);
#pragma unroll 2
        for (int i = 0; i < 32; ++i) {
            if (i < 31 || !seg_end) { ng = *(const v4u*)(UP + (r0 + i + 1) * UPC + c0); nv = *(const v4u*)(UP + (r0 + i + 1) * UPC + DFF + c0); }
            else { ng = (v4u){0u, 0u, 0u, 0u}; nv = ng; }
            v4u o;
#pragma unroll
            for (int q = 0; q < 4; ++q) {
                float res[2];
#pragma unroll
                for (int e = 0; e < 2; ++e) {
                    const int ci = 2 * q + e;
                    const float gp = e ? bf2f(pg[q] >> 16) : bf2f(pg[q] & 0xffffu), gc = e ? bf2f(cg[q] >> 16) : bf2f(cg[q] & 0xffffu), gn = e ? bf2f(ng[q] >> 16) : bf2f(ng[q] & 0xffffu);
                    const float vp = e ? bf2f(pv[q] >> 16) : bf2f(pv[q] & 0xffffu), vc = e ? bf2f(cvv[q] >> 16) : bf2f(cvv[q] & 0xffffu), vn = e ? bf2f(nv[q] >> 16) : bf2f(nv[q] & 0xffffu);
                    const float yg = bb[0][ci] + w[0][0][ci] * gp + w[0][1][ci] * gc + w[0][2][ci] * gn;
                    const float yv = bb[1][ci] + w[1][0][ci] * vp + w[1][1][ci] * vc + w[1][2][ci] * vn;
                    res[e] = silu_f(yg) * yv;
                }
                o[q] = pk2(res[0], res[1]);
            }
            *(v4u*)(ACT + (r0 + i) * DFF + c0) = o;
            pg = cg; pv = cvv; cg = ng; cvv = nv;
        }
    }
}

__device__ __forceinline__ kptr_t kargs_fresh() { kptr_t p = (kptr_t)__builtin_amdgcn_kernarg_segment_ptr(); asm volatile("" : "+s"(p)); return p; }
#define KIN(i)  (*(const float* const AS4*)(kp + 8 * (i)))
#define KOUT()  (*(float* const AS4*)(kp + 176))
#define KWS()   (*(unsigned char* const AS4*)(kp + 184))
#define PH_BEGIN \
    int tid = threadIdx.x; asm volatile("" : "+v"(tid)); \
    const int lane = tid & 63, wave = __builtin_amdgcn_readfirstlane(tid >> 6); \
    int bx = blockIdx.x; asm volatile("" : "+s"(bx)); int G = gridDim.x; asm volatile("" : "+s"(G)); \
    const int gw = bx * NWAVES + wave, NGW = G * NWAVES, gtid = bx * NTHR + tid, NT = G * NTHR; \
    const kptr_t kp = kargs_fresh(); unsigned char* const ws = KWS(); \
    (void)lane; (void)gw; (void)NGW; (void)gtid; (void)NT; (void)ws;

template <int SEL>
__device__ __forceinline__ void convert_item(int l, int r, kptr_t kp, unsigned char* ws, LAS float* scr, int lane) {
    unsigned char* wb = ws + WS_W + (size_t)l * W_LAYER; const float* MOD = (const float*)(ws + WS_MOD) + (size_t)l * 5 * NMODC;
    if (SEL & 1) { if (r < CI_IN) { p0_transpose_item<true>(KIN(I_WIN) + (size_t)l * DM * INC, DM, INC, (bf16*)(wb + W_IN), scr, r, lane, (float*)(ws + WS_SWIN) + (size_t)l * 5 * INC, MOD + 0 * DM); return; } r -= CI_IN; }
    if (SEL & 2) { if (r < CI_OUT) { p0_transpose_item<false>(KIN(I_WOUT) + (size_t)l * DM * DM, DM, DM, (bf16*)(wb + W_OUT), scr, r, lane, nullptr, nullptr); return; } r -= CI_OUT; }
    if (SEL & 4) { if (r < CI_UP) { p0_transpose_item<true>(KIN(I_WUP) + (size_t)l * DM * UPC, DM, UPC, (bf16*)(wb + W_UP), scr, r, lane, (float*)(ws + WS_SWUP) + (size_t)l * 5 * UPC, MOD + 3 * DM); return; } r -= CI_UP; }
    if (SEL & 8) { p0_transpose_item<false>(KIN(I_WDN) + (size_t)l * DFF * DM, DFF, DM, (bf16*)(wb + W_DN), scr, r, lane, nullptr, nullptr); }
}

__global__ void __launch_bounds__(NTHR, 2) mk_fwd(Args a_unused) {
    extern __shared__ __attribute__((aligned(16))) unsigned char lds[];
    LAS unsigned char* ldsp = (LAS unsigned char*)lds;
    int lo, hi;
    { const kptr_t kp = kargs_fresh(); lo = *(const int AS4*)(kp + 192); hi = *(const int AS4*)(kp + 196); }
    for (int u = threadIdx.x; u < (LDS_BYTES - LDSCTL_OFF) / 4; u += NTHR) ((LAS unsigned*)(ldsp + LDSCTL_OFF))[u] = 0u;
    __syncthreads();
#if MK_ONE_LAUNCH
    XcdBarrier bar;
    { const kptr_t kp = kargs_fresh(); bar = xcd_barrier_post((unsigned*)(KWS() + WS_CTL) + CW_BAR, (volatile LAS unsigned*)(ldsp + MISC_OFF) + 8); }
#define GRID_BAR() xcd_barrier(bar)
#else
#define GRID_BAR() do { } while (0)
#endif
#define IN(k) (lo <= (k) && (k) < hi)

    if (IN(0)) {
        PH_BEGIN
        float* MOD = (float*)(ws + WS_MOD);
        p0_mod(KIN(I_C), KIN(I_CCTX), KIN(I_WADA), KIN(I_BADA), ldsp, MOD, tid, lane, wave, bx, G);
        if (bx == G - 1) {
            float* LBS = (float*)(ws + WS_MISC); float* RCOS = (float*)(ws + WS_MISC + 16384); float* RSIN = (float*)(ws + WS_MISC + 24576);
            const float* lbp = KIN(I_LBP);
            for (int i = tid; i < 1024; i += NTHR) { const int dir = i >> 9, ci = i & 511; float v[DEPTH], mx = -3.0e38f;
#pragma unroll
                for (int l = 0; l < DEPTH; ++l) { v[l] = lbp[(dir * DEPTH + l) * 512 + ci]; mx = fmaxf(mx, v[l]); }
                float s = 0.f;
#pragma unroll
                for (int l = 0; l < DEPTH; ++l) { v[l] = expf(v[l] - mx); s += v[l]; }
                float cum = 0.f;
#pragma unroll
                for (int l = 0; l < DEPTH; ++l) { if (l > 0) cum += v[l] / s; LBS[(dir * DEPTH + l) * 512 + ci] = cum; } }
            for (int i = tid; i < 2048; i += NTHR) { const int pos = i >> 5, fi = i & 31; const float inv = powf(10000.f, -(float)fi / 32.f); const float ang = (float)pos * inv; RCOS[i] = cosf(ang); RSIN[i] = sinf(ang); }
        }
        __syncthreads();
        {
            LAS float* scr = (LAS float*)(ldsp + wave * 16384);
            for (int it = gw; it < convert_count<2 | 8>(); it += NGW) convert_item<2 | 8>(0, it, kp, ws, scr, lane);
        }
        GRID_BAR();
    }

    if (IN(1)) { PH_BEGIN
        const float* MOD = (const float*)(ws + WS_MOD);
        {
            const float* xin = KIN(I_X); const float* cin = KIN(I_CTX); bf16* H = (bf16*)(ws + WS_H); float* RS0 = (float*)(ws + WS_RS); const float* g = KIN(I_N1G);
            for (int m = gw; m < R; m += NGW) {
                const int b = m / TB, t = m - b * TB; const float* mrow = MOD + (size_t)(t >= SEQ ? 4 : b) * NMODC;
                const v4f* xr = (const v4f*)(t < SEQ ? xin + ((size_t)b * SEQ + t) * DM : cin + ((size_t)b * CTXL + (t - SEQ)) * DM) + lane; float ss = 0.f;
#pragma unroll
                for (int j = 0; j < 8; ++j) { const v4f v = xr[64 * j]; ss += (v.x * v.x + v.y * v.y) + (v.z * v.z + v.w * v.w); const int c = 4 * lane + 256 * j;
                    const v4f y = v * *(const v4f*)(g + c) * (1.f + *(const v4f*)(mrow + 1 * DM + c));
                    v2u w; w.x = pk2(y.x, y.y); w.y = pk2(y.z, y.w); *(v2u*)(H + (size_t)m * DM + c) = w; }
                ss = wave_sum(ss); if (lane == 0) RS0[m] = ss;
            } }
        {
            float* GS = (float*)(ws + WS_GS); const float* g1 = KIN(I_N1G); const float* g2 = KIN(I_N2G);
            for (int i = gtid; i < DEPTH * 2 * 5 * DM; i += NT) { const int c = i & (DM - 1), r = (i >> 11) % 5, wl = i / (5 * DM), which = wl & 1, l = wl >> 1;
                GS[i] = (which ? g2 : g1)[l * DM + c] * (1.f + MOD[(size_t)(l * 5 + r) * NMODC + (which ? 4 : 1) * DM + c]); } }
        {
            LAS float* scr = (LAS float*)(ldsp + wave * 16384);
            for (int it = gw; it < convert_count<1 | 4>(); it += NGW) convert_item<1 | 4>(0, it, kp, ws, scr, lane);
        }
        GRID_BAR();
    }

#pragma unroll 1
    for (int l = 0; l < DEPTH; ++l) {
        const int pb = 2 + 9 * l; const bool last = (l == DEPTH - 1);
#define MODL ((const float*)(ws + WS_MOD) + (size_t)l * 5 * NMODC)
#define WB   (ws + WS_W + (size_t)l * W_LAYER)
#define RSL(s_) ((float*)(ws + WS_RS) + (size_t)(s_) * R)
#define GSL(l_, which_) ((const float*)(ws + WS_GS) + (size_t)((l_) * 2 + (which_)) * 5 * DM)
        if (IN(pb + 0)) { PH_BEGIN
            pg8::Gemm g{(const bf16*)(ws + WS_H), (const bf16*)(WB + W_IN), R, INC, DM}; TileOrder S; S.init2(INC, G, bx, false);
            EpiBf16N E{(bf16*)(ws + WS_PROJ), INC, RSL(2 * l), (const float*)(ws + WS_SWIN) + (size_t)l * 5 * INC};
            pg8::gemm_phase<EpiBf16N, TileOrder, true, true>(ldsp, g, S, E);
            GRID_BAR();
        }
        if (IN(pb + 1)) { PH_BEGIN
            const bf16* PROJ = (const bf16*)(ws + WS_PROJ);
            qknorm_phase(PROJ, (bf16*)(ws + WS_QN), (bf16*)(ws + WS_KN), KIN(I_QG) + l * 128, KIN(I_KG) + l * 128, (const float*)(ws + WS_MISC + 16384), (const float*)(ws + WS_MISC + 24576), gw, NGW, lane);
            {   const int nch = last ? 32 : 34, nU = NB * nch * 4;
                for (int u = bx; u < nU; u += G) { const int g = u & 3, bn = u >> 2, b = bn / nch, n = bn - b * nch;
                    sg_unit(b, n, g, l, PROJ, (bf16*)(ws + WS_MIX), KIN(I_SGG) + l * 512, KIN(I_SGW), KIN(I_SGB), ldsp, tid, lane, wave); } }
            hgrn_pre(l, PROJ, (const float*)(ws + WS_MISC), ws + WS_QF, ws + WS_KF, ws + WS_VF, ws + WS_PF, (float*)(ws + WS_DF), (float*)(ws + WS_HS), (float*)(ws + WS_HD), ldsp, bx, G, tid, lane, wave);
            GRID_BAR();
        }
        if (IN(pb + 2)) { PH_BEGIN
            hgrn_scan((float*)(ws + WS_HS), (const float*)(ws + WS_HD), gtid, NT);
            const int nU = last ? 512 : 544;
            for (int u = bx; u < nU; u += G) {
                int b, hq, row_q, row_k, seq;
                if (u < 512) { const int xcd = u & 7, idx = u >> 3; b = xcd >> 1; hq = (xcd & 1) * 4 + (idx >> 4); row_k = b * TB; row_q = row_k + (idx & 15) * 256; seq = TB; }
                else { const int uc = u - 512; b = uc >> 3; hq = uc & 7; row_k = b * TB + SEQ; row_q = row_k; seq = CTXL; }
                const int kvh = hq >> 2;
                att::attn_dense_body((const bf16*)(ws + WS_QN) + (size_t)row_q * 1024 + hq * 128, (const bf16*)(ws + WS_KN) + (size_t)row_k * 256 + kvh * 128,
                                     (const bf16*)(ws + WS_PROJ) + (size_t)row_k * INC + C_AV + kvh * 128, (bf16*)(ws + WS_MIX) + (size_t)row_q * DM + hq * 128, seq, (char*)lds);
            }
            GRID_BAR();
        }
        if (IN(pb + 3)) { PH_BEGIN
            for (int u = bx; u < 32 * NSC; u += G) hgrn_unit2<true>(u & 31, u >> 5, ws + WS_QF, ws + WS_KF, ws + WS_VF, ws + WS_PF, (const float*)(ws + WS_DF), (float*)(ws + WS_HS), (float*)(ws + WS_HD), (float*)(ws + WS_HO), ldsp, tid, lane, wave);
            GRID_BAR();
        }
        if (IN(pb + 4)) { PH_BEGIN hg_combine((const float*)(ws + WS_HO), (const bf16*)(ws + WS_PROJ), (bf16*)(ws + WS_MIX), KIN(I_HGG) + l * 128, last, gw, NGW, lane); GRID_BAR(); }
        if (IN(pb + 5)) { PH_BEGIN
            pg8::Gemm g{(const bf16*)(ws + WS_MIX), (const bf16*)(WB + W_OUT), R, DM, DM}; TileOrder S; S.init2(DM, G, bx, last);
            EpiResGate<true> E{(float*)(ws + WS_X), MODL, 2, (bf16*)(ws + WS_H), GSL(l, 1), RSL(2 * l + 1), l == 0 ? KIN(I_X) : nullptr, l == 0 ? KIN(I_CTX) : nullptr};
            pg8::gemm_phase<EpiResGate<true>, TileOrder, true, true>(ldsp, g, S, E);
            if (!last) {
                const int nfull = (G == 256) ? 32 : 0; LAS float* scr = (LAS float*)(ldsp + wave * 16384);
                if (bx >= nfull) for (int it = (bx - nfull) * NWAVES + wave; it < convert_count<1 | 2>(); it += (G - nfull) * NWAVES) convert_item<1 | 2>(l + 1, it, kp, ws, scr, lane);
            }
            GRID_BAR();
        }
        if (IN(pb + 6)) { PH_BEGIN
            pg8::Gemm g{(const bf16*)(ws + WS_H), (const bf16*)(WB + W_UP), R, UPC, DM}; TileOrder S; S.init2(UPC, G, bx, last);
            EpiBf16N E{(bf16*)(ws + WS_UP), UPC, RSL(2 * l + 1), (const float*)(ws + WS_SWUP) + (size_t)l * 5 * UPC};
            pg8::gemm_phase<EpiBf16N, TileOrder, true, true>(ldsp, g, S, E);
            GRID_BAR();
        }
        if (IN(pb + 7)) { PH_BEGIN conv_act_phase((const bf16*)(ws + WS_UP), (bf16*)(ws + WS_ACT), KIN(I_CW) + (size_t)l * 3 * UPC, KIN(I_CB) + (size_t)l * UPC, last, gtid, NT); GRID_BAR(); }
        if (IN(pb + 8)) { PH_BEGIN
            pg8::Gemm g{(const bf16*)(ws + WS_ACT), (const bf16*)(WB + W_DN), R, DM, DFF}; TileOrder S; S.init2(DM, G, bx, last);
            if (!last) { EpiResGate<true> E{(float*)(ws + WS_X), MODL, 5, (bf16*)(ws + WS_H), GSL(l + 1, 0), RSL(2 * l + 2), nullptr, nullptr};
                pg8::gemm_phase<EpiResGate<true>, TileOrder, true, true>(ldsp, g, S, E);
                const int nfull = (G == 256) ? 32 : 0; LAS float* scr = (LAS float*)(ldsp + wave * 16384);
                if (bx >= nfull) for (int it = (bx - nfull) * NWAVES + wave; it < convert_count<4 | 8>(); it += (G - nfull) * NWAVES) convert_item<4 | 8>(l + 1, it, kp, ws, scr, lane); }
            else { EpiResGate<false> E{(float*)(ws + WS_X), MODL, 5, nullptr, nullptr, nullptr, nullptr, nullptr};
                pg8::gemm_phase<EpiResGate<false>, TileOrder, true, true>(ldsp, g, S, E); }
            GRID_BAR();
        }
    }
    if (IN(NPHASE - 1)) { PH_BEGIN
        const float* g = KIN(I_FNG); const float* X = (const float*)(ws + WS_X); float* out = KOUT();
        for (int m = gw; m < NB * SEQ; m += NGW) {
            const int b = m >> 12, t = m & 4095;
            const v4f* xr = (const v4f*)(X + (size_t)(b * TB + t) * DM) + lane;
            v4f v[8]; float ss = 0.f;
#pragma unroll
            for (int j = 0; j < 8; ++j) { v[j] = xr[64 * j]; ss += (v[j].x * v[j].x + v[j].y * v[j].y) + (v[j].z * v[j].z + v[j].w * v[j].w); }
            const float rstd = 1.0f / sqrtf(wave_sum(ss) * (1.f / DM) + EPS);
            v4f* orow = (v4f*)(out + (size_t)m * DM) + lane;
#pragma unroll
            for (int j = 0; j < 8; ++j) orow[64 * j] = v[j] * rstd * *(const v4f*)(g + 4 * lane + 256 * j);
        }
    }
#undef IN
}

extern "C" void kernel_launch(void* const* d_in, const int* in_sizes, int n_in, void* d_out, int out_size, void* d_ws, size_t ws_size, hipStream_t stream) {
    static int grid = 0;
    if (grid == 0) {
        if (n_in != 22 || in_sizes[0] != NB * SEQ * DM || out_size != NB * SEQ * DM || ws_size < WS_END) {
            fprintf(stderr, "kernel_launch: unexpected shapes (n_in %d in0 %d out %d ws %zu, need ws >= %zu); nothing launched\n", n_in, n_in > 0 ? in_sizes[0] : -1, out_size, ws_size, (size_t)WS_END); grid = -1; return; }
        int dev = 0, cus = 0, per_cu = 0;
        if (hipGetDevice(&dev) != hipSuccess || hipDeviceGetAttribute(&cus, hipDeviceAttributeMultiprocessorCount, dev) != hipSuccess) { grid = -1; return; }
        if (hipFuncSetAttribute((const void*)mk_fwd, hipFuncAttributeMaxDynamicSharedMemorySize, LDS_BYTES) != hipSuccess) { fprintf(stderr, "kernel_launch: hipFuncSetAttribute failed\n"); grid = -1; return; }
        if (hipOccupancyMaxActiveBlocksPerMultiprocessor(&per_cu, (const void*)mk_fwd, NTHR, LDS_BYTES) != hipSuccess || per_cu < 1)
            fprintf(stderr, "kernel_launch: note: occupancy query reports %d workgroups per CU\n", per_cu);
        (void)hipGetLastError();
        grid = cus;
    }
    if (grid < 0) return;
    if (hipMemsetAsync((char*)d_ws + WS_CTL, 0, CTL_ZERO_BYTES, stream) != hipSuccess) return;
    Args a{};
    for (int i = 0; i < 22; ++i) a.in[i] = (const float*)d_in[i];
    a.out = (float*)d_out; a.ws = (unsigned char*)d_ws;
#if MK_ONE_LAUNCH
    a.ph_lo = 0; a.ph_hi = NPHASE;
    hipLaunchKernelGGL(mk_fwd, dim3(grid), dim3(NTHR), LDS_BYTES, stream, a);
#else
    for (int p = 0; p < NPHASE; ++p) { a.ph_lo = p; a.ph_hi = p + 1; hipLaunchKernelGGL(mk_fwd, dim3(grid), dim3(NTHR), LDS_BYTES, stream, a); }
#endif
    const hipError_t le = hipPeekAtLastError();
    if (le != hipSuccess) fprintf(stderr, "kernel_launch: launch failed: %s\n", hipGetErrorName(le));
}
```

Before: 9.582 ms.

## Store HGRN outputs as bf16 via LDS staging and double-buffer chunk loads

Several separate changes land together. The HGRN output pass now keeps two register prefetch sets (A/B) so loads run two steps ahead. Each step's output tile is staged in LDS and written to global as coalesced 16-byte bf16 stores instead of scattered fp32 scalar stores, which halves HO traffic for hg_combine. The inline-asm bf16 pack is replaced with a compiler builtin conversion so the scheduler can move it, __syncthreads is replaced with a lighter LDS barrier macro, and the adaLN reduction uses ping-pong LDS buffers to drop one barrier per iteration. Rounding HO to bf16 before the two directions are summed adds a small precision loss.

Result: no change. 9.566 ms (-0.2%).

```diff
diff --git a/kernel.hip b/kernel.hip
--- a/kernel.hip
+++ b/kernel.hip
@@ -237,10 +237,12 @@
 #define AS4 __attribute__((address_space(4)))
 typedef const AS4 unsigned char* kptr_t;
 #define LDS_WAIT() asm volatile("s_waitcnt lgkmcnt(0)" ::: "memory")
+#define LDS_BAR() do { asm volatile("s_waitcnt lgkmcnt(0)" ::: "memory"); __builtin_amdgcn_s_barrier(); asm volatile("" ::: "memory"); } while (0)
 __device__ __forceinline__ float bf2f(unsigned u) { return __uint_as_float(u << 16); }
 __device__ __forceinline__ unsigned f2bf(float f) { unsigned u = __float_as_uint(f); return (u + 0x7fffu + ((u >> 16) & 1u)) >> 16; }
 __device__ __forceinline__ unsigned pk2(float lo, float hi) { return f2bf(lo) | (f2bf(hi) << 16); }
-__device__ __forceinline__ unsigned cvtpk_rne(float lo, float hi) { unsigned r; asm volatile("v_cvt_pk_bf16_f32 %0, %1, %2" : "=v"(r) : "v"(lo), "v"(hi)); return r; }
+typedef float cvt_f32x2 __attribute__((ext_vector_type(2))); typedef __bf16 cvt_bf16x2 __attribute__((ext_vector_type(2)));
+__device__ __forceinline__ unsigned cvtpk_rne(float lo, float hi) { const cvt_f32x2 v = {lo, hi}; return __builtin_bit_cast(unsigned, __builtin_convertvector(v, cvt_bf16x2)); }
 __device__ __forceinline__ float dpp_f(float v, const int ctrl_unused) { return v; }
 #define DPP_ADD(v, ctrl) ((v) + __builtin_bit_cast(float, __builtin_amdgcn_update_dpp(0, __builtin_bit_cast(int, (v)), (ctrl), 0xf, 0xf, false)))
 __device__ __forceinline__ float wave_sum(float v) {
@@ -327,7 +329,7 @@
     __device__ void init2(int N, int G_, int c_, bool skip_) { skip = skip_; init(skip_ ? NB * SEQ : R, N, G_, c_); }
     __device__ bool next(int i, pg8::Unit& u) const { if (!pg8::StaticOrder::next(i, u)) return false; if (skip) u.pm += u.pm >> 4; return true; }
 };
-__device__ __forceinline__ unsigned cvt_pk2(float lo, float hi) { unsigned r; asm volatile("v_cvt_pk_bf16_f32 %0, %1, %2" : "=v"(r) : "v"(lo), "v"(hi)); return r; }
+__device__ __forceinline__ unsigned cvt_pk2(float lo, float hi) { return cvtpk_rne(lo, hi); }
 template <bool MAKE_H>
 struct EpiResGate {
     static constexpr bool PERM = false, AFTER_DRAIN = false;
@@ -517,12 +519,14 @@
 
 __device__ __forceinline__ void p0_mod(const float* cin, const float* ccin, const float* wada, const float* bada, LAS unsigned char* lds, float* MOD, int tid, int lane, int wave, int bx, int G) {
     LAS float* sc = (LAS float*)lds;
-    LAS float* red = (LAS float*)(lds + 40960);
+    LAS float* red0 = (LAS float*)(lds + 40960);
     for (int i = tid; i < 5 * DM; i += NTHR) { const int r = i >> 11, k = i & 2047; const float v = r < 4 ? cin[r * DM + k] : ccin[k]; sc[i] = silu_f(v); }
-    __syncthreads();
-    for (int it = bx; it < 768; it += G) {
+    LDS_BAR();
+    int par = 0;
+    for (int it = bx; it < 768; it += G, par ^= 1) {
         const int cb = it >> 2, kq = it & 3, l = cb / 48, n0 = (cb % 48) * 256, kbase = 512 * kq + 64 * wave;
         const float* wp = wada + ((size_t)l * DM + kbase) * NMODC + n0 + 4 * lane;
+        LAS float* red = red0 + par * (8 * 5 * 256);
         v4f acc[5];
 #pragma unroll
         for (int r = 0; r < 5; ++r) acc[r] = (v4f){0.f, 0.f, 0.f, 0.f};
@@ -534,13 +538,13 @@
         }
 #pragma unroll
         for (int r = 0; r < 5; ++r) *(LAS v4f*)(red + (wave * 5 + r) * 256 + 4 * lane) = acc[r];
-        __syncthreads();
+        LDS_BAR();
         for (int o = tid; o < 1280; o += NTHR) { const int r = o >> 8, ci = o & 255; float s = (kq == 0) ? bada[l * NMODC + n0 + ci] : 0.f;
 #pragma unroll
             for (int w = 0; w < 8; ++w) s += red[(w * 5 + r) * 256 + ci];
             unsafeAtomicAdd(MOD + (size_t)(l * 5 + r) * NMODC + n0 + ci, s); }
-        __syncthreads();
-    }
+    }
+    LDS_BAR();
 }
 template <bool SWACC>
 __device__ __forceinline__ void p0_transpose_item(const float* W, int K, int N, bf16* WT, LAS float* scr, int item, int lane, float* sw, const float* sh) {
@@ -614,7 +618,7 @@
 }
 typedef short hbf16x8 __attribute__((ext_vector_type(8)));
 __device__ __forceinline__ v4f mfma_bf(v4u a, v4u b, v4f c) { return __builtin_amdgcn_mfma_f32_16x16x32_bf16(__builtin_bit_cast(hbf16x8, a), __builtin_bit_cast(hbf16x8, b), c, 0, 0, 0); }
-__device__ __forceinline__ unsigned cvtpk_hw(float lo, float hi) { unsigned r; asm volatile("v_cvt_pk_bf16_f32 %0, %1, %2" : "=v"(r) : "v"(lo), "v"(hi)); return r; }
+__device__ __forceinline__ unsigned cvtpk_hw(float lo, float hi) { return cvtpk_rne(lo, hi); }
 constexpr int SG_PB = 272;
 __device__ __forceinline__ void sg_unit(int b, int n, int g, int l, const bf16* PROJ, bf16* MIX, const float* sgg, const float* sgw, const float* sgb, LAS unsigned char* Vt, int tid, int lane, int wave) {
     const int row0 = b * TB + n * 128, c4 = lane >> 4, l15 = lane & 15;
@@ -642,7 +646,7 @@
 #pragma unroll
         for (int i = 0; i < 32; ++i) *(LAS bf16*)(Vt + (32 * q + i) * SG_PB + 2 * s) = (bf16)(cvtpk_hw(ge[i] * rstd * gp[i], 0.f) & 0xffffu);
     }
-    __syncthreads();
+    LDS_BAR();
 #pragma unroll
     for (int dt = 0; dt < 8; ++dt) {
         v4f acc = (v4f){0.f, 0.f, 0.f, 0.f};
@@ -652,7 +656,7 @@
         v2u o; o.x = cvtpk_hw(u0 * (acc[0] + bsv), u1 * (acc[1] + bsv)); o.y = cvtpk_hw(u2 * (acc[2] + bsv), u3 * (acc[3] + bsv));
         *(v2u*)(MIX + orow * DM + 1536 + g * 128 + 16 * dt + 4 * c4) = o;
     }
-    __syncthreads();
+    LDS_BAR();
 }
 
 __device__ __forceinline__ int hg_row(int b, int dir, int P) {
@@ -707,7 +711,7 @@
 #pragma unroll
             for (int i = 1; i < 4; ++i) cs[e][i] += cs[e][i - 1];
         T[jj * 64 + kp] = (v2f){cs[0][3], cs[1][3]};
-        __syncthreads();
+        LDS_BAR();
         v2f pre = (v2f){0.f, 0.f}, bend = pre, b15 = pre;
 #pragma unroll
         for (int w = 0; w < 8; ++w) { const v2f t = T[w * 64 + kp]; bend += t; if (w < 4) b15 += t; if (w < jj) pre += t; }
@@ -737,7 +741,7 @@
             *(LAS v2u*)(L + PL_KF + fo) = w0; *(LAS v2u*)(L + PL_KF + fo + 16) = w1;
             *(LAS v2u*)(L + PL_VF + fo) = vfa; *(LAS v2u*)(L + PL_VF + fo + 16) = vfb; }
         if (jj == 0) { const v2f dd = (v2f){__builtin_amdgcn_exp2f(bend.x), __builtin_amdgcn_exp2f(bend.y)}; *(v2f*)(DF + (size_t)it * 128 + 2 * kp) = dd; *(LAS v2f*)(L + PL_DD + 8 * kp) = dd; }
-        __syncthreads();
+        LDS_BAR();
         if (wave < 3) {
             const LAS unsigned char* qa = L + PL_QP + ((wave == 0 ? 0 : 16) + l15) * 272 + c4 * 16;
             const LAS unsigned char* kb = (wave == 0 ? L + PL_KP0 + l15 * 272 : L + PL_KP1 + ((wave == 2 ? 16 : 0) + l15) * 272) + c4 * 16;
@@ -751,7 +755,7 @@
         } else if (wave == 3) {
             if (lane < 32) { unsigned zz; asm volatile("v_mov_b32 %0, 0" : "=v"(zz)); *(LAS v4u*)(L + PL_PF + (32 + lane) * 16) = (v4u){zz, zz, zz, zz}; }
         }
-        __syncthreads();
+        LDS_BAR();
         if ((s & 7) < NSC - 1) {
             const v4u vfr = *(const LAS v4u*)(L + PL_VF + (wave * 64 + lane) * 16);
 #pragma unroll
@@ -774,25 +778,40 @@
             for (int kt = 0; kt < 8; ++kt) *(v4f*)(HD + (size_t)s * 128 + 16 * kt + 4 * c4) = dprod[kt];
         }
     }
-    __syncthreads();
+    LDS_BAR();
     }
 #undef PRE_LOAD
 }
-constexpr int HU_Q = 0, HU_K = 8192, HU_P = 16384, HU_D = 18432, HU_SLOT = 18944;
+constexpr int HU_Q = 0, HU_K = 8192, HU_P = 16384, HU_D = 18432, HU_SLOT = 18944, HU_OT = 2 * HU_SLOT + 1024  ;
 template <bool WITH_OUT>
 __device__ __forceinline__ void hgrn_unit2(int chain, int sc, const unsigned char* QF, const unsigned char* KF, const unsigned char* VF, const unsigned char* PF, const float* DF,
-                                           float* HS, float* HD, float* HO, LAS unsigned char* L, int tid, int lane, int wave) {
+                                           float* HS, float* HD, bf16* HO, LAS unsigned char* L, int tid, int lane, int wave) {
+    static_assert(WITH_OUT, "the local-state recurrence lives in hgrn_pre now");
     const int dir = chain & 1, bh = chain >> 1, b = bh >> 2, h = bh & 3, c4 = lane >> 4, l15 = lane & 15;
-    v4f acc[8], dprod[8];
+    v4f acc[8];
     const size_t item0 = (size_t)chain * NCH + sc * SCH;
-    v4u rq, rk, rp, rd;
-#define HU_LOAD(it_) do { if (WITH_OUT) rq = *(const v4u*)(QF + (it_) * 8192 + tid * 16); rk = *(const v4u*)(KF + (it_) * 8192 + tid * 16); \
-        if (WITH_OUT && tid < 128) rp = *(const v4u*)(PF + (it_) * 2048 + tid * 16); if (tid < 32) rd = *(const v4u*)((const unsigned char*)DF + (it_) * 512 + tid * 16); } while (0)
-#define HU_WRITE(s_) do { LAS unsigned char* sl_ = L + (s_) * HU_SLOT; if (WITH_OUT) *(LAS v4u*)(sl_ + HU_Q + tid * 16) = rq; *(LAS v4u*)(sl_ + HU_K + tid * 16) = rk; \
-        if (WITH_OUT && tid < 128) *(LAS v4u*)(sl_ + HU_P + tid * 16) = rp; if (tid < 32) *(LAS v4u*)(sl_ + HU_D + tid * 16) = rd; } while (0)
-    HU_LOAD(item0);
-    v4u vf = ((const v4u*)(VF + item0 * 8192))[wave * 64 + lane];
-    if (WITH_OUT && sc > 0) {
+    v4u rqA, rkA, rpA, rdA, vfA, rqB, rkB, rpB, rdB, vfB, vf;
+#define HU_LOAD(S_, it_) do { rq##S_ = *(const v4u*)(QF + (it_) * 8192 + tid * 16); rk##S_ = *(const v4u*)(KF + (it_) * 8192 + tid * 16); \
+        if (tid < 128) rp##S_ = *(const v4u*)(PF + (it_) * 2048 + tid * 16); if (tid < 32) rd##S_ = *(const v4u*)((const unsigned char*)DF + (it_) * 512 + tid * 16); \
+        vf##S_ = ((const v4u*)(VF + (it_) * 8192))[wave * 64 + lane]; } while (0)
+#define HU_WRITE(S_, s_) do { LAS unsigned char* sl_ = L + (s_) * HU_SLOT; *(LAS v4u*)(sl_ + HU_Q + tid * 16) = rq##S_; *(LAS v4u*)(sl_ + HU_K + tid * 16) = rk##S_; \
+        if (tid < 128) *(LAS v4u*)(sl_ + HU_P + tid * 16) = rp##S_; if (tid < 32) *(LAS v4u*)(sl_ + HU_D + tid * 16) = rd##S_; } while (0)
+#define HU_FLUSH(step_) do { const int t_ = tid >> 4; const int row_ = hg_row(b, dir, 32 * (sc * SCH + (step_)) + t_); \
+        *(v4u*)(HO + ((size_t)dir * R + row_) * 512 + h * 128 + 8 * (tid & 15)) = *(const LAS v4u*)(L + HU_OT + ((step_) & 1) * 8192 + tid * 16); } while (0)
+#define HU_COMPUTE(step_) do { const LAS unsigned char* sl = L + ((step_) & 1) * HU_SLOT; \
+        v4u sb[4]; \
+        _Pragma("unroll") for (int ks = 0; ks < 4; ++ks) { sb[ks].x = cvtpk_hw(acc[2 * ks][0], acc[2 * ks][1]); sb[ks].y = cvtpk_hw(acc[2 * ks][2], acc[2 * ks][3]); \
+            sb[ks].z = cvtpk_hw(acc[2 * ks + 1][0], acc[2 * ks + 1][1]); sb[ks].w = cvtpk_hw(acc[2 * ks + 1][2], acc[2 * ks + 1][3]); } \
+        _Pragma("unroll") for (int mt = 0; mt < 2; ++mt) { \
+            v4f o = (v4f){0.f, 0.f, 0.f, 0.f}; \
+            _Pragma("unroll") for (int ks = 0; ks < 4; ++ks) o = mfma_bf(*(const LAS v4u*)(sl + HU_Q + ((mt * 4 + ks) * 64 + lane) * 16), sb[ks], o); \
+            o = mfma_bf(*(const LAS v4u*)(sl + HU_P + (mt * 64 + lane) * 16), vf, o); \
+            _Pragma("unroll") for (int r = 0; r < 4; ++r) *(LAS bf16*)(L + HU_OT + ((step_) & 1) * 8192 + ((16 * mt + 4 * c4 + r) * 128 + 16 * wave + l15) * 2) = (bf16)bf1(o[r]); } \
+        _Pragma("unroll") for (int kt = 0; kt < 8; ++kt) { const v4f d = *(const LAS v4f*)(sl + HU_D + (16 * kt + 4 * c4) * 4); \
+            acc[kt] = acc[kt] * d; acc[kt] = mfma_bf(*(const LAS v4u*)(sl + HU_K + (kt * 64 + lane) * 16), vf, acc[kt]); } } while (0)
+    HU_LOAD(A, item0);
+    HU_LOAD(B, item0 + 1);
+    if (sc > 0) {
         const float* slot = HS + (size_t)(chain * NSC + sc - 1) * 16384;
 #pragma unroll
         for (int kt = 0; kt < 8; ++kt)
@@ -802,51 +821,30 @@
 #pragma unroll
         for (int kt = 0; kt < 8; ++kt) acc[kt] = (v4f){0.f, 0.f, 0.f, 0.f};
     }
-#pragma unroll
-    for (int kt = 0; kt < 8; ++kt) dprod[kt] = (v4f){1.f, 1.f, 1.f, 1.f};
-    HU_WRITE(0);
-    __syncthreads();
+    HU_WRITE(A, 0); vf = vfA;
+    LDS_BAR();
 #pragma unroll 1
-    for (int step = 0; step < SCH; ++step) {
-        const LAS unsigned char* sl = L + (step & 1) * HU_SLOT;
-        v4u vfn = vf;
-        if (step < SCH - 1) { HU_LOAD(item0 + step + 1); vfn = ((const v4u*)(VF + (item0 + step + 1) * 8192))[wave * 64 + lane]; }
-        if (WITH_OUT) {
-            v4u sb[4];
-#pragma unroll
-            for (int ks = 0; ks < 4; ++ks) { sb[ks].x = cvtpk_hw(acc[2 * ks][0], acc[2 * ks][1]); sb[ks].y = cvtpk_hw(acc[2 * ks][2], acc[2 * ks][3]);
-                sb[ks].z = cvtpk_hw(acc[2 * ks + 1][0], acc[2 * ks + 1][1]); sb[ks].w = cvtpk_hw(acc[2 * ks + 1][2], acc[2 * ks + 1][3]); }
-#pragma unroll
-            for (int mt = 0; mt < 2; ++mt) {
-                v4f o = (v4f){0.f, 0.f, 0.f, 0.f};
-#pragma unroll
-                for (int ks = 0; ks < 4; ++ks) o = mfma_bf(*(const LAS v4u*)(sl + HU_Q + ((mt * 4 + ks) * 64 + lane) * 16), sb[ks], o);
-                o = mfma_bf(*(const LAS v4u*)(sl + HU_P + (mt * 64 + lane) * 16), vf, o);
-#pragma unroll
-                for (int r = 0; r < 4; ++r) { const int row = hg_row(b, dir, 32 * (sc * SCH + step) + 16 * mt + 4 * c4 + r);
-                    HO[((size_t)dir * R + row) * 512 + h * 128 + 16 * wave + l15] = o[r]; }
-            }
-        }
-#pragma unroll
-        for (int kt = 0; kt < 8; ++kt) { const v4f d = *(const LAS v4f*)(sl + HU_D + (16 * kt + 4 * c4) * 4);
-            acc[kt] = acc[kt] * d; acc[kt] = mfma_bf(*(const LAS v4u*)(sl + HU_K + (kt * 64 + lane) * 16), vf, acc[kt]); if (!WITH_OUT) dprod[kt] = dprod[kt] * d; }
-        if (step < SCH - 1) HU_WRITE((step + 1) & 1);
-        vf = vfn;
-        __syncthreads();
-    }
+    for (int step = 0; step < SCH; step += 2) {
+        if (step + 2 < SCH) HU_LOAD(A, item0 + step + 2);
+        if (step > 0) HU_FLUSH(step - 1);
+        HU_COMPUTE(step);
+        if (step + 1 < SCH) { HU_WRITE(B, 1); vf = vfB; }
+        LDS_BAR();
+        if (step + 1 < SCH) {
+            if (step + 3 < SCH) HU_LOAD(B, item0 + step + 3);
+            HU_FLUSH(step);
+            HU_COMPUTE(step + 1);
+            if (step + 2 < SCH) { HU_WRITE(A, 0); vf = vfA; }
+            LDS_BAR();
+        }
+    }
+    HU_FLUSH(SCH - 1);
+    LDS_BAR();
 #undef HU_LOAD
 #undef HU_WRITE
-    if (!WITH_OUT) {
-        float* slot = HS + (size_t)(chain * NSC + sc) * 16384;
-#pragma unroll
-        for (int kt = 0; kt < 8; ++kt)
-#pragma unroll
-            for (int r = 0; r < 4; ++r) slot[(16 * kt + 4 * c4 + r) * 128 + 16 * wave + l15] = acc[kt][r];
-        if (wave == 0 && l15 == 0) {
-#pragma unroll
-            for (int kt = 0; kt < 8; ++kt) *(v4f*)(HD + (chain * NSC + sc) * 128 + 16 * kt + 4 * c4) = dprod[kt];
-        }
-    }
+#undef HU_COMPUTE
+#undef HU_FLUSH
+    (void)HD;
 }
 __device__ __forceinline__ void hgrn_scan(float* HS, const float* HD, int gtid, int NT) {
     for (int e = gtid; e < 32 * 4096; e += NT) {
@@ -860,23 +858,23 @@
         for (int s = 0; s < NSC - 1; ++s) { st = st * dd[s] + tmp[s]; p[(size_t)s * 4096] = st; }
     }
 }
-__device__ __forceinline__ void hg_combine(const float* HO, const bf16* PROJ, bf16* MIX, const float* hgg, bool skip_ctx, int gw, int NGW, int lane) {
+__device__ __forceinline__ void hg_combine(const bf16* HO, const bf16* PROJ, bf16* MIX, const float* hgg, bool skip_ctx, int gw, int NGW, int lane) {
     const float g0 = hgg[2 * lane], g1 = hgg[2 * lane + 1];
 #pragma unroll 1
     for (int m0 = 4 * gw; m0 < R; m0 += 4 * NGW) {
         const int b = m0 / TB, t = m0 - b * TB; if (t >= SEQ && skip_ctx) continue;
-        v2f a[4][4], c[4][4]; unsigned w2[4][4];
+        unsigned a[4][4], c[4][4], w2[4][4];
 #pragma unroll
         for (int rr = 0; rr < 4; ++rr)
 #pragma unroll
-            for (int h = 0; h < 4; ++h) { const float* p0 = HO + (size_t)(m0 + rr) * 512 + h * 128 + 2 * lane;
-                a[rr][h] = *(const v2f*)p0; c[rr][h] = *(const v2f*)(p0 + (size_t)R * 512);
+            for (int h = 0; h < 4; ++h) { const bf16* p0 = HO + (size_t)(m0 + rr) * 512 + h * 128 + 2 * lane;
+                a[rr][h] = *(const unsigned*)p0; c[rr][h] = *(const unsigned*)(p0 + (size_t)R * 512);
                 w2[rr][h] = *(const unsigned*)(PROJ + (size_t)(m0 + rr) * INC + C_HGT + h * 128 + 2 * lane); }
 #pragma unroll
         for (int rr = 0; rr < 4; ++rr)
 #pragma unroll
             for (int h = 0; h < 4; ++h) {
-                const float o0 = a[rr][h].x + c[rr][h].x, o1 = a[rr][h].y + c[rr][h].y;
+                const float o0 = bf2f(a[rr][h] & 0xffffu) + bf2f(c[rr][h] & 0xffffu), o1 = bf2f(a[rr][h] >> 16) + bf2f(c[rr][h] >> 16);
                 const float rstd = __builtin_amdgcn_rsqf(wave_sum(o0 * o0 + o1 * o1) * (1.f / 128.f) + EPS);
                 const float y0 = o0 * rstd * g0 * silu_f(bf2f(w2[rr][h] & 0xffffu)), y1 = o1 * rstd * g1 * silu_f(bf2f(w2[rr][h] >> 16));
                 *(unsigned*)(MIX + (size_t)(m0 + rr) * DM + 1024 + h * 128 + 2 * lane) = cvtpk_rne(y0, y1);
@@ -1050,10 +1048,10 @@
             GRID_BAR();
         }
         if (IN(pb + 3)) { PH_BEGIN
-            for (int u = bx; u < 32 * NSC; u += G) hgrn_unit2<true>(u & 31, u >> 5, ws + WS_QF, ws + WS_KF, ws + WS_VF, ws + WS_PF, (const float*)(ws + WS_DF), (float*)(ws + WS_HS), (float*)(ws + WS_HD), (float*)(ws + WS_HO), ldsp, tid, lane, wave);
+            for (int u = bx; u < 32 * NSC; u += G) hgrn_unit2<true>(u & 31, u >> 5, ws + WS_QF, ws + WS_KF, ws + WS_VF, ws + WS_PF, (const float*)(ws + WS_DF), (float*)(ws + WS_HS), (float*)(ws + WS_HD), (bf16*)(ws + WS_HO), ldsp, tid, lane, wave);
             GRID_BAR();
         }
-        if (IN(pb + 4)) { PH_BEGIN hg_combine((const float*)(ws + WS_HO), (const bf16*)(ws + WS_PROJ), (bf16*)(ws + WS_MIX), KIN(I_HGG) + l * 128, last, gw, NGW, lane); GRID_BAR(); }
+        if (IN(pb + 4)) { PH_BEGIN hg_combine((const bf16*)(ws + WS_HO), (const bf16*)(ws + WS_PROJ), (bf16*)(ws + WS_MIX), KIN(I_HGG) + l * 128, last, gw, NGW, lane); GRID_BAR(); }
         if (IN(pb + 5)) { PH_BEGIN
             pg8::Gemm g{(const bf16*)(ws + WS_MIX), (const bf16*)(WB + W_OUT), R, DM, DM}; TileOrder S; S.init2(DM, G, bx, last);
             EpiResGate<true> E{(float*)(ws + WS_X), MODL, 2, (bf16*)(ws + WS_H), GSL(l, 1), RSL(2 * l + 1), l == 0 ? KIN(I_X) : nullptr, l == 0 ? KIN(I_CTX) : nullptr};
```
